# Kernel tuning notes

Hardware: AMD Instinct MI355X
Metric: run time of the kernel (lower is better)

## Reference

```python
"""Two layers of a hybrid chunk-causal streaming-encoder trunk.

Each layer (sandwich RMSNorm around every sub-layer):
  h   = RMSNorm_pre(x)
  u   = h @ W_in                       single combined projection, columns split among head groups
  A   = chunked attention (own chunk + 8 previous chunks) with learned clipped relative-position bias
  Bc  = Conformer conv module (GLU -> causal depthwise conv w=31 -> LayerNorm -> swish)
  C   = chunkwise-recurrent multi-scale retention with swish output gate
  x   = x + RMSNorm_post(concat(A, Bc, C) @ W_out)
  x   = x + RMSNorm_post2(relu(RMSNorm_pre2(x) @ W_up)^2 @ W_down)

Input  x: (BATCH, SEQ, D_MODEL) float32; parameters stacked with a leading DEPTH axis.
Output:   (BATCH, SEQ, D_MODEL).
"""
import jax, jax.numpy as jnp
from jax import lax

D_MODEL = 1024
BATCH = 4
SEQ = 8192
DEPTH = 2

CHUNK = 64
HEAD_DIM = 64
ATT_HEADS = 6
ATT_WIDTH = ATT_HEADS * HEAD_DIM
ATT_LEFT_CHUNKS = 8
ATT_BAND = (ATT_LEFT_CHUNKS + 1) * CHUNK
REL_CLIP = 128
CONV_WIDTH = D_MODEL // 4
CONV_KERNEL = 31
RET_HEADS = 6
RET_WIDTH = RET_HEADS * HEAD_DIM
D_MIX = ATT_WIDTH + CONV_WIDTH + RET_WIDTH
D_IN = 3 * ATT_WIDTH + 2 * CONV_WIDTH + 4 * RET_WIDTH
SPLITS = (ATT_WIDTH, 2 * ATT_WIDTH, 3 * ATT_WIDTH,
          3 * ATT_WIDTH + 2 * CONV_WIDTH,
          3 * ATT_WIDTH + 2 * CONV_WIDTH + RET_WIDTH,
          3 * ATT_WIDTH + 2 * CONV_WIDTH + 2 * RET_WIDTH,
          3 * ATT_WIDTH + 2 * CONV_WIDTH + 3 * RET_WIDTH)
D_FF = 4 * D_MODEL
ROPE_BASE = 10000.0
EPS = 1e-6
NEG_INF = -1e30


def rms_norm(x, g):
    xf = x.astype(jnp.float32)
    y = xf * lax.rsqrt(jnp.mean(xf * xf, axis=-1, keepdims=True) + EPS)
    return (y * g.astype(jnp.float32)).astype(x.dtype)


def layer_norm(x):
    xf = x.astype(jnp.float32)
    mu = jnp.mean(xf, axis=-1, keepdims=True)
    var = jnp.mean(jnp.square(xf - mu), axis=-1, keepdims=True)
    return (xf - mu) * lax.rsqrt(var + EPS)


def chunk_attention(q, k, v, rel_bias):
    """q,k,v: (B,S,ATT_WIDTH); rel_bias: (ATT_HEADS, 2*REL_CLIP+1)."""
    b, s, _ = q.shape
    nc = s // CHUNK
    shp = (b, nc, CHUNK, ATT_HEADS, HEAD_DIM)
    q = q.reshape(shp) * (HEAD_DIM ** -0.5)
    k = k.reshape(shp)
    v = v.reshape(shp)
    pad = ((0, 0), (ATT_LEFT_CHUNKS, 0), (0, 0), (0, 0), (0, 0))
    kp, vp = jnp.pad(k, pad), jnp.pad(v, pad)
    band_idx = jnp.arange(nc)[:, None] + jnp.arange(ATT_LEFT_CHUNKS + 1)[None, :]
    kb = kp[:, band_idx].reshape(b, nc, ATT_BAND, ATT_HEADS, HEAD_DIM)
    vb = vp[:, band_idx].reshape(b, nc, ATT_BAND, ATT_HEADS, HEAD_DIM)
    scores = jnp.einsum('bnqhd,bnkhd->bnhqk', q, kb).astype(jnp.float32)
    qpos = jnp.arange(CHUNK)
    kpos = jnp.arange(ATT_BAND)
    rel = qpos[:, None] + ATT_LEFT_CHUNKS * CHUNK - kpos[None, :]
    rel_idx = jnp.clip(rel, -REL_CLIP, REL_CLIP) + REL_CLIP
    bias = rel_bias[:, rel_idx].astype(jnp.float32)
    key_chunk = jnp.arange(nc)[:, None] + (kpos // CHUNK)[None, :] - ATT_LEFT_CHUNKS
    valid = key_chunk >= 0
    scores = jnp.where(valid[None, :, None, None, :], scores + bias[None, None], NEG_INF)
    p = jax.nn.softmax(scores, axis=-1).astype(v.dtype)
    o = jnp.einsum('bnhqk,bnkhd->bnqhd', p, vb)
    return o.reshape(b, s, ATT_WIDTH)


def conv_module(u, conv_w, conv_b, ln_g, ln_b):
    """u: (B,S,2*CONV_WIDTH) -> (B,S,CONV_WIDTH). Final pointwise projection is W_out."""
    a, gate = jnp.split(u, 2, axis=-1)
    y = a * jax.nn.sigmoid(gate)
    y = jnp.pad(y, ((0, 0), (CONV_KERNEL - 1, 0), (0, 0)))
    y = lax.conv_general_dilated(y, conv_w[:, None, :], (1,), 'VALID',
                                 dimension_numbers=('NWC', 'WIO', 'NWC'),
                                 feature_group_count=CONV_WIDTH) + conv_b
    y = layer_norm(y) * ln_g.astype(jnp.float32) + ln_b.astype(jnp.float32)
    return jax.nn.silu(y).astype(u.dtype)


def rotary(x, pos):
    """x: (B,S,H,D); pos: (S,) float32."""
    half = HEAD_DIM // 2
    inv = 1.0 / (ROPE_BASE ** jnp.linspace(0.0, 1.0, half, dtype=jnp.float32))
    ang = pos[:, None] * inv[None, :]
    cos = jnp.cos(ang)[None, :, None, :]
    sin = jnp.sin(ang)[None, :, None, :]
    x1 = x[..., :half].astype(jnp.float32)
    x2 = x[..., half:].astype(jnp.float32)
    out = jnp.concatenate([x1 * cos - x2 * sin, x2 * cos + x1 * sin], axis=-1)
    return out.astype(x.dtype)


def retention(q, k, v, g):
    """Chunkwise-recurrent multi-scale retention. q,k,v,g: (B,S,RET_WIDTH)."""
    b, s, _ = q.shape
    nc = s // CHUNK
    dt = q.dtype
    pos = jnp.arange(s, dtype=jnp.float32)
    q = rotary(q.reshape(b, s, RET_HEADS, HEAD_DIM), pos)
    k = rotary(k.reshape(b, s, RET_HEADS, HEAD_DIM), pos) * (HEAD_DIM ** -0.5)
    shp = (b, nc, CHUNK, RET_HEADS, HEAD_DIM)
    qc, kc, vc = q.reshape(shp), k.reshape(shp), v.reshape(shp)
    log_g = jnp.log1p(-(2.0 ** (-5.0 - jnp.arange(RET_HEADS, dtype=jnp.float32))))
    idx = jnp.arange(CHUNK, dtype=jnp.float32)
    diff = idx[:, None] - idx[None, :]
    intra = jnp.where(diff >= 0, jnp.exp(jnp.maximum(diff, 0.0) * log_g[:, None, None]), 0.0)
    xi = jnp.exp((idx + 1.0)[None, :] * log_g[:, None]).astype(dt)
    zeta = jnp.exp((CHUNK - 1.0 - idx)[None, :] * log_g[:, None]).astype(dt)
    gamma_c = jnp.exp(CHUNK * log_g).astype(dt)
    sc = jnp.einsum('bnihd,bnjhd->bnhij', qc, kc) * intra.astype(dt)
    y_intra = jnp.einsum('bnhij,bnjhe->bnihe', sc, vc)
    kv = jnp.einsum('bnjhd,hj,bnjhe->nbhde', kc, zeta, vc)

    def step(state, kv_n):
        return state * gamma_c[None, :, None, None] + kv_n, state

    _, state_prev = lax.scan(step, jnp.zeros_like(kv[0]), kv)
    y_cross = jnp.einsum('bnihd,hi,nbhde->bnihe', qc, xi, state_prev)
    y = (y_intra + y_cross).reshape(b, s, RET_HEADS, HEAD_DIM)
    y = layer_norm(y).reshape(b, s, RET_WIDTH)
    return (jax.nn.silu(g.astype(jnp.float32)) * y).astype(dt)


def hybrid_layer(x, g_mix_pre, g_mix_post, g_mlp_pre, g_mlp_post, w_in, rel_bias,
                 conv_w, conv_b, conv_ln_g, conv_ln_b, w_out, w_up, w_down):
    h = rms_norm(x, g_mix_pre)
    u = h @ w_in
    aq, ak, av, cu, rq, rk, rv, rg = jnp.split(u, SPLITS, axis=-1)
    y_att = chunk_attention(aq, ak, av, rel_bias)
    y_conv = conv_module(cu, conv_w, conv_b, conv_ln_g, conv_ln_b)
    y_ret = retention(rq, rk, rv, rg)
    mix = jnp.concatenate([y_att, y_conv, y_ret], axis=-1) @ w_out
    x = x + rms_norm(mix, g_mix_post)
    h = rms_norm(x, g_mlp_pre)
    f = jnp.square(jax.nn.relu(h @ w_up)) @ w_down
    return x + rms_norm(f, g_mlp_post)


def setup_inputs(seed: int = 0) -> dict:
    key = jax.random.key(seed)
    ks = jax.random.split(key, 16)
    f32 = jnp.float32

    def nrm(k, shape, scale):
        return jax.random.normal(k, shape, f32) * scale

    def gain(k, shape):
        return 1.0 + nrm(k, shape, 0.02)

    return {
        "x": nrm(ks[0], (BATCH, SEQ, D_MODEL), 1.0),
        "norm_mix_pre": gain(ks[1], (DEPTH, D_MODEL)),
        "norm_mix_post": gain(ks[2], (DEPTH, D_MODEL)),
        "norm_mlp_pre": gain(ks[3], (DEPTH, D_MODEL)),
        "norm_mlp_post": gain(ks[4], (DEPTH, D_MODEL)),
        "w_in": nrm(ks[5], (DEPTH, D_MODEL, D_IN), D_MODEL ** -0.5),
        "attn_rel_bias": nrm(ks[6], (DEPTH, ATT_HEADS, 2 * REL_CLIP + 1), 0.5),
        "conv_w": nrm(ks[7], (DEPTH, CONV_KERNEL, CONV_WIDTH), CONV_KERNEL ** -0.5),
        "conv_b": nrm(ks[8], (DEPTH, CONV_WIDTH), 0.02),
        "conv_ln_g": gain(ks[9], (DEPTH, CONV_WIDTH)),
        "conv_ln_b": nrm(ks[10], (DEPTH, CONV_WIDTH), 0.02),
        "w_out": nrm(ks[11], (DEPTH, D_MIX, D_MODEL), D_MIX ** -0.5),
        "w_up": nrm(ks[12], (DEPTH, D_MODEL, D_FF), D_MODEL ** -0.5),
        "w_down": nrm(ks[13], (DEPTH, D_FF, D_MODEL), D_FF ** -0.5),
    }


def reference(x, norm_mix_pre, norm_mix_post, norm_mlp_pre, norm_mlp_post, w_in,
              attn_rel_bias, conv_w, conv_b, conv_ln_g, conv_ln_b, w_out, w_up, w_down):
    for l in range(DEPTH):
        x = hybrid_layer(x, norm_mix_pre[l], norm_mix_post[l], norm_mlp_pre[l], norm_mlp_post[l],
                         w_in[l], attn_rel_bias[l], conv_w[l], conv_b[l], conv_ln_g[l],
                         conv_ln_b[l], w_out[l], w_up[l], w_down[l])
    return x
```

## Files before the change

kernel.hip:

```cpp
#include <hip/hip_runtime.h>
#include <hip/hip_cooperative_groups.h>
#include <cstdio>
#include <cstdint>
#include <cmath>
namespace cg = cooperative_groups;
namespace pg8 {
#define PG8_LAS __attribute__((address_space(3)))
typedef unsigned short bf16_t;
typedef short bf16x8 __attribute__((ext_vector_type(8)));
typedef float f32x4 __attribute__((ext_vector_type(4)));
typedef unsigned u32x4 __attribute__((ext_vector_type(4)));
constexpr int BM = 256, BK = 64, HALF = 128, HTB = HALF * BK * 2  , STAGE_BYTES = 8 * HTB, NXCD = 8, WGM = 8;

__host__ __device__ __forceinline__ int lds_byte(int r, int c) { const int st = (r >> 4) * 2 + (c >> 5), rr = r & 15, cc = c & 31, ob = rr * 64 + cc * 2; return st * 1024 + (ob ^ (((ob >> 9) & 1) << 5)); }
__host__ __device__ __forceinline__ void stage_rc(int b, int& R, int& C) { const int st = b / 1024, sb = b % 1024, swz = sb ^ (((sb >> 9) & 1) << 5); R = (st >> 1) * 16 + swz / 64; C = (st & 1) * 32 + (swz % 64) / 2; }
__host__ __device__ __forceinline__ int perm32(int rho) { const int n = rho >> 4, i = rho & 15; return 8 * (i >> 2) + 4 * n + (i & 3); }

struct Unit { int pm, pn; };
struct Gemm { const bf16_t* A; const bf16_t* Bt; int M, N, K; };

struct StaticOrder {
    int nM, nN, nwg, G, c;
    __host__ __device__ void init(int M, int N, int G_, int c_) { nM = M / BM; nN = N / BM; nwg = nM * nN; G = G_; c = c_; }
    __host__ __device__ bool next(int i, Unit& u) const {
        const long L = (long)i * G + c; if (L >= nwg) return false;
        int wgid = (int)L; { const int q = nwg / NXCD, r = nwg % NXCD, xcd = wgid % NXCD, off = wgid / NXCD; wgid = (xcd < r ? xcd * (q + 1) : r * (q + 1) + (xcd - r) * q) + off; }
        const int nig = WGM * nN, gid = wgid / nig, fm = gid * WGM, gsz = (nM - fm) < WGM ? (nM - fm) : WGM;
        u.pm = fm + ((wgid % nig) % gsz); u.pn = (wgid % nig) / gsz; return true;
    }
    __device__ __forceinline__ void a_ready(const Unit&) const {}
    __device__ __forceinline__ void done(const Unit&) const {}
};


__device__ __forceinline__ unsigned cvt_pk_bf16(float lo, float hi) { unsigned r; asm volatile("v_cvt_pk_bf16_f32 %0, %1, %2" : "=v"(r) : "v"(lo), "v"(hi)); return r; }
struct EpiOut {
    static constexpr bool PERM = true, AFTER_DRAIN = false;
    bf16_t* O; int ldc; int act;
    __device__ __forceinline__ void operator()(const f32x4 (&acc)[2][2][4][2], const Unit& u, int wr, int wc, int fr, int fq) const {
        const int row0 = u.pm * BM + wr * 64 + fr; const int col0 = u.pn * BM + wc * 32 + 8 * fq;
#pragma unroll
        for (int ai = 0; ai < 2; ++ai)
#pragma unroll
            for (int m = 0; m < 4; ++m) { bf16_t* rowp = O + (size_t)(row0 + ai * HALF + m * 16) * ldc + col0;
#pragma unroll
                for (int bj = 0; bj < 2; ++bj) { f32x4 v0 = acc[ai][bj][m][0], v1 = acc[ai][bj][m][1];
                    if (act) {
#pragma unroll
                        for (int e = 0; e < 4; ++e) { float a = fmaxf(v0[e], 0.f), b = fmaxf(v1[e], 0.f); v0[e] = a * a; v1[e] = b * b; } }
                    u32x4 w; w.x = cvt_pk_bf16(v0[0], v0[1]); w.y = cvt_pk_bf16(v0[2], v0[3]); w.z = cvt_pk_bf16(v1[0], v1[1]); w.w = cvt_pk_bf16(v1[2], v1[3]);
                    *(u32x4*)(rowp + bj * HALF) = w; } }
    }
};

template <class Epi, class Sched, bool ALIGN_EPI = false, bool SP2 = false>
__device__ __forceinline__ void gemm_phase(PG8_LAS unsigned char* lds, const Gemm g, const Sched& S, const Epi& E) {
    const int tid = threadIdx.x, wid = __builtin_amdgcn_readfirstlane(tid >> 6), lane = tid & 63, wr = wid >> 2, wc = wid & 3, fr = lane & 15, fq = lane >> 4;
    const int K = g.K, nt = K / BK;
    unsigned voffA[2], voffB[2];
#pragma unroll
    for (int i = 0; i < 2; ++i) { int R, C; stage_rc(tid * 16 + i * 8192, R, C); const int Rb = Epi::PERM ? ((R & ~31) + perm32(R & 31)) : R;
        voffA[i] = (unsigned)(R * K + C) * 2u; voffB[i] = (unsigned)(Rb * K + C) * 2u; }
    const size_t kstep = (size_t)(BK * 2);
    const size_t hstep = (size_t)HALF * K * 2;
    const size_t tstep = 2 * hstep;
    const unsigned ldsw = (unsigned)wid * 1024u;
    const int aoff = lds_byte(wr * 64 + fr, fq * 8), boff = lds_byte(wc * 32 + fr, fq * 8);
#define PG8_SA(b, h) (((b) * 2 + (h)) * HTB)
#define PG8_SB(b, h) ((4 + (b) * 2 + (h)) * HTB)
#define PG8_STAGE(bufoff, gbase, voff) do { _Pragma("unroll") for (int _i = 0; _i < 2; ++_i) \
        __builtin_amdgcn_global_load_lds((const unsigned*)((const char*)(gbase) + (voff)[_i]), (PG8_LAS unsigned*)(lds + (bufoff) + ldsw + _i * 8192), 16, 0, 0); } while (0)
#define PG8_LDA(dst, b, h) do { _Pragma("unroll") for (int m = 0; m < 4; ++m) _Pragma("unroll") for (int k = 0; k < 2; ++k) dst[m][k] = *(const PG8_LAS bf16x8*)(lds + PG8_SA(b, h) + aoff + m * 2048 + k * 1024); } while (0)
#define PG8_LDB(dst, b, h) do { _Pragma("unroll") for (int n = 0; n < 2; ++n) _Pragma("unroll") for (int k = 0; k < 2; ++k) dst[n][k] = *(const PG8_LAS bf16x8*)(lds + PG8_SB(b, h) + boff + n * 2048 + k * 1024); } while (0)
#define PG8_MMA(ai, bj, At, Bt) do { __builtin_amdgcn_s_setprio(1); _Pragma("unroll") for (int m = 0; m < 4; ++m) _Pragma("unroll") for (int n = 0; n < 2; ++n) _Pragma("unroll") for (int k = 0; k < 2; ++k) \
        acc[ai][bj][m][n] = __builtin_amdgcn_mfma_f32_16x16x32_bf16(Bt[n][k], At[m][k], acc[ai][bj][m][n], 0, 0, 0); __builtin_amdgcn_s_setprio(0); } while (0)
#define PG8_WAIT_V(n) asm volatile("s_waitcnt vmcnt(" #n ")" ::: "memory")
#define PG8_WAIT_L(n) asm volatile("s_waitcnt lgkmcnt(" #n ")" ::: "memory")
#define PG8_BAR __builtin_amdgcn_s_barrier()
#define PG8_SCHED __builtin_amdgcn_sched_barrier(0)
    Unit cur, nxt; int ui = 0;
    if (!S.next(0, cur)) return;
    f32x4 acc[2][2][4][2];
#pragma unroll
    for (int a = 0; a < 2; ++a)
#pragma unroll
        for (int b = 0; b < 2; ++b)
#pragma unroll
            for (int m = 0; m < 4; ++m)
#pragma unroll
                for (int n = 0; n < 2; ++n) acc[a][b][m][n] = (f32x4){0.f, 0.f, 0.f, 0.f};
    bf16x8 At[4][2], B0[2][2], B1[2][2];
    const char* cA = (const char*)g.A + (size_t)cur.pm * tstep; const char* cB = (const char*)g.Bt + (size_t)cur.pn * tstep;
    S.a_ready(cur);
    if constexpr (SP2) {
        PG8_STAGE(PG8_SB(0, 0), cB, voffB); PG8_STAGE(PG8_SB(0, 1), cB + hstep, voffB); PG8_STAGE(PG8_SA(0, 0), cA, voffA); PG8_STAGE(PG8_SA(0, 1), cA + hstep, voffA);
        if (wr == 1) PG8_BAR;
        PG8_WAIT_V(2); PG8_BAR;
        PG8_STAGE(PG8_SB(1, 0), cB + kstep, voffB); PG8_STAGE(PG8_SA(1, 0), cA + kstep, voffA); PG8_STAGE(PG8_SB(1, 1), cB + hstep + kstep, voffB);
        PG8_WAIT_V(6); PG8_BAR;
    } else {
        PG8_STAGE(PG8_SB(0, 0), cB, voffB); PG8_STAGE(PG8_SA(0, 0), cA, voffA); PG8_STAGE(PG8_SB(0, 1), cB + hstep, voffB); PG8_STAGE(PG8_SA(0, 1), cA + hstep, voffA);
        if (wr == 1) PG8_BAR;
        PG8_WAIT_V(4); PG8_BAR;
        PG8_STAGE(PG8_SB(1, 0), cB + kstep, voffB); PG8_STAGE(PG8_SA(1, 0), cA + kstep, voffA); PG8_STAGE(PG8_SB(1, 1), cB + hstep + kstep, voffB);
        PG8_WAIT_V(6); PG8_BAR;
    }
    for (;;) {
        const bool has_next = S.next(ui + 1, nxt);
        const char* nA = has_next ? (const char*)g.A + (size_t)nxt.pm * tstep : cA; const char* nB = has_next ? (const char*)g.Bt + (size_t)nxt.pn * tstep : cB;
        for (int t = 0; t < nt; t += 2) {
            const bool last = (t == nt - 2);
            const char* a1 = cA + (size_t)(t + 1) * kstep;
            const char* a2 = last ? nA : cA + (size_t)(t + 2) * kstep; const char* b2 = last ? nB : cB + (size_t)(t + 2) * kstep;
            const char* a3 = a2 + kstep; const char* b3 = b2 + kstep;
            if (last && has_next) S.a_ready(nxt);
            if constexpr (SP2) {
            PG8_LDB(B0, 0, 0); PG8_LDB(B1, 0, 1); PG8_SCHED; PG8_LDA(At, 0, 0); PG8_STAGE(PG8_SA(1, 1), a1 + hstep, voffA);
            PG8_WAIT_V(8); PG8_WAIT_L(0); PG8_BAR; PG8_MMA(0, 0, At, B0); PG8_MMA(0, 1, At, B1); PG8_BAR; PG8_SCHED;
            PG8_LDA(At, 0, 1); PG8_STAGE(PG8_SB(0, 0), b2, voffB); PG8_STAGE(PG8_SB(0, 1), b2 + hstep, voffB); PG8_STAGE(PG8_SA(0, 0), a2, voffA);
            PG8_WAIT_V(8); PG8_WAIT_L(0); PG8_BAR; PG8_MMA(1, 0, At, B0); PG8_MMA(1, 1, At, B1); PG8_BAR; PG8_SCHED;
            PG8_LDB(B0, 1, 0); PG8_LDB(B1, 1, 1); PG8_SCHED; PG8_LDA(At, 1, 0); PG8_STAGE(PG8_SA(0, 1), a2 + hstep, voffA);
            PG8_WAIT_V(8); PG8_WAIT_L(0); PG8_BAR; PG8_MMA(0, 0, At, B0); PG8_MMA(0, 1, At, B1); PG8_BAR; PG8_SCHED;
            PG8_LDA(At, 1, 1); PG8_STAGE(PG8_SB(1, 0), b3, voffB); PG8_STAGE(PG8_SB(1, 1), b3 + hstep, voffB); PG8_STAGE(PG8_SA(1, 0), a3, voffA);
            PG8_WAIT_V(8); PG8_WAIT_L(0); PG8_BAR; PG8_MMA(1, 0, At, B0); PG8_MMA(1, 1, At, B1); PG8_BAR; PG8_SCHED;
            } else {
            PG8_LDB(B0, 0, 0); PG8_SCHED; PG8_LDA(At, 0, 0); PG8_STAGE(PG8_SA(1, 1), a1 + hstep, voffA);
            PG8_WAIT_L(8); PG8_BAR; PG8_WAIT_L(0); PG8_MMA(0, 0, At, B0); PG8_BAR; PG8_SCHED;
            PG8_LDB(B1, 0, 1); PG8_STAGE(PG8_SB(0, 0), b2, voffB);
            PG8_BAR; PG8_WAIT_L(0); PG8_MMA(0, 1, At, B1); PG8_BAR;
            PG8_LDA(At, 0, 1); PG8_STAGE(PG8_SA(0, 0), a2, voffA);
            PG8_BAR; PG8_WAIT_L(0); PG8_MMA(1, 0, At, B0); PG8_BAR; PG8_SCHED;
            PG8_STAGE(PG8_SB(0, 1), b2 + hstep, voffB);
            PG8_WAIT_V(6); PG8_BAR; PG8_MMA(1, 1, At, B1); PG8_BAR;
            PG8_LDB(B0, 1, 0); PG8_SCHED; PG8_LDA(At, 1, 0); PG8_STAGE(PG8_SA(0, 1), a2 + hstep, voffA);
            PG8_WAIT_L(8); PG8_BAR; PG8_WAIT_L(0); PG8_MMA(0, 0, At, B0); PG8_BAR; PG8_SCHED;
            PG8_LDB(B1, 1, 1); PG8_STAGE(PG8_SB(1, 0), b3, voffB);
            PG8_BAR; PG8_WAIT_L(0); PG8_MMA(0, 1, At, B1); PG8_BAR;
            PG8_LDA(At, 1, 1); PG8_STAGE(PG8_SA(1, 0), a3, voffA);
            PG8_BAR; PG8_WAIT_L(0); PG8_MMA(1, 0, At, B0); PG8_BAR; PG8_SCHED;
            PG8_STAGE(PG8_SB(1, 1), b3 + hstep, voffB);
            PG8_WAIT_V(6); PG8_BAR; PG8_MMA(1, 1, At, B1); PG8_BAR;
            }
        }
        if constexpr (ALIGN_EPI) { if (wr == 0) PG8_BAR; }
        if constexpr (!Epi::AFTER_DRAIN) { E(acc, cur, wr, wc, fr, fq); S.done(cur); }
        if (!has_next) break;
#pragma unroll
        for (int a = 0; a < 2; ++a)
#pragma unroll
            for (int b = 0; b < 2; ++b)
#pragma unroll
                for (int m = 0; m < 4; ++m)
#pragma unroll
                    for (int n = 0; n < 2; ++n) acc[a][b][m][n] = (f32x4){0.f, 0.f, 0.f, 0.f};
        cur = nxt; cA = nA; cB = nB; ++ui;
        if constexpr (ALIGN_EPI) { if (wr == 1) PG8_BAR; }
    }
    PG8_WAIT_V(0);
    if constexpr (!ALIGN_EPI) { if (wr == 0) PG8_BAR; }
    PG8_BAR;
    if constexpr (Epi::AFTER_DRAIN) { E.fused(acc, cur, wr, wc, fr, fq, lds, wid, lane); S.done(cur); }
#undef PG8_SA
#undef PG8_SB
#undef PG8_STAGE
#undef PG8_LDA
#undef PG8_LDB
#undef PG8_MMA
#undef PG8_WAIT_V
#undef PG8_WAIT_L
#undef PG8_BAR
#undef PG8_SCHED
}
}

#define LAS __attribute__((address_space(3)))
typedef unsigned short bf16;
typedef short bf16x8 __attribute__((ext_vector_type(8)));
typedef float f32x4 __attribute__((ext_vector_type(4)));
typedef unsigned u32x4 __attribute__((ext_vector_type(4)));
typedef unsigned u32x2 __attribute__((ext_vector_type(2)));
constexpr int NWAVES = 8, NT = 512;
constexpr int BATCH = 4, SEQ = 8192, DM = 1024, M = BATCH * SEQ, DEPTH = 2;
constexpr int NC = SEQ / 64, AH = 6, RH = 6, CW = 256, CK = 31;
constexpr int DIN = 3200, DINP = 3328, DFF = 4096;
constexpr int U_AQ = 0, U_AK = 384, U_AV = 768, U_CA = 1152, U_CG = 1408, U_RQ = 1664, U_RK = 2048, U_RV = 2432, U_RG = 2816;
constexpr int Y_ATT = 0, Y_CONV = 384, Y_RET = 640;
constexpr float EPS = 1e-6f, LOG2E = 1.4426950408889634f;
constexpr size_t MiB = 1u << 20;
constexpr size_t WS_ROPE = 1 * MiB;
constexpr size_t WS_WIN = 4 * MiB;
constexpr size_t WS_WOUT = 17 * MiB;
constexpr size_t WS_WUP = 21 * MiB;
constexpr size_t WS_WDN = 37 * MiB;
constexpr size_t WS_H = 54 * MiB;
constexpr size_t WS_MIX = 118 * MiB;
constexpr size_t WS_KV = 118 * MiB;
constexpr size_t WS_ST = 182 * MiB;
constexpr size_t WS_U = 240 * MiB;
constexpr size_t WS_YMIX = 448 * MiB;
constexpr size_t WS_F1 = 240 * MiB;
constexpr size_t WS_END = 512 * MiB;
constexpr int LDS_BYTES = 147456;

__device__ __forceinline__ float bflo(unsigned w) { return __uint_as_float(w << 16); }
__device__ __forceinline__ float bfhi(unsigned w) { return __uint_as_float(w & 0xffff0000u); }
__device__ __forceinline__ unsigned pk2(float lo, float hi) { return pg8::cvt_pk_bf16(lo, hi); }
__device__ __forceinline__ float wave_sum(float v) {
#pragma unroll
    for (int o = 1; o < 64; o <<= 1) v += __shfl_xor(v, o);
    return v;
}
__device__ __forceinline__ float fexp2(float x) { return __builtin_amdgcn_exp2f(x); }
__device__ __forceinline__ float sigmoidf_(float x) { return __builtin_amdgcn_rcpf(1.f + fexp2(-x * LOG2E)); }
#define LDS_BARRIER() do { asm volatile("s_waitcnt lgkmcnt(0)" ::: "memory"); __builtin_amdgcn_s_barrier(); asm volatile("" ::: "memory"); } while (0)
#define MFMA16(a, b, c) __builtin_amdgcn_mfma_f32_16x16x32_bf16((a), (b), (c), 0, 0, 0)

struct Args {
    const float* x; const float* g_mix_pre; const float* g_mix_post; const float* g_mlp_pre; const float* g_mlp_post;
    const float* w_in; const float* rel_bias; const float* conv_w; const float* conv_b; const float* conv_ln_g; const float* conv_ln_b;
    const float* w_out; const float* w_up; const float* w_down;
    float* out; unsigned char* ws;
    int ph_lo, ph_hi;
};

__device__ __forceinline__ void transpose_item(const float* W, int K, int N, bf16* WT, LAS float* scr, int item, int lane) {
    const int nblk = N / 32, kb = item / nblk, nb = item % nblk, k0 = 64 * kb, n0 = 32 * nb;
#pragma unroll 8
    for (int i = 0; i < 32; ++i) { const int kk = 2 * i + (lane >> 5); scr[kk * 33 + (lane & 31)] = W[(size_t)(k0 + kk) * N + n0 + (lane & 31)]; }
    asm volatile("s_waitcnt lgkmcnt(0)" ::: "memory");
    const int c = lane & 7;
#pragma unroll
    for (int j = 0; j < 4; ++j) { const int n = (lane >> 3) + 8 * j; const LAS float* s = scr + (8 * c) * 33 + n;
        u32x4 o; o.x = pk2(s[0 * 33], s[1 * 33]); o.y = pk2(s[2 * 33], s[3 * 33]); o.z = pk2(s[4 * 33], s[5 * 33]); o.w = pk2(s[6 * 33], s[7 * 33]);
        *(u32x4*)(WT + (size_t)(n0 + n) * K + k0 + 8 * c) = o; }
    asm volatile("s_waitcnt lgkmcnt(0)" ::: "memory");
}
__device__ __forceinline__ void rms_row_to_bf16(const float* xrow, const float* g, bf16* orow, int lane) {
    const f32x4* xr = (const f32x4*)xrow + lane; const f32x4* gr = (const f32x4*)g + lane;
    f32x4 v[4]; float s = 0.f;
#pragma unroll
    for (int j = 0; j < 4; ++j) { v[j] = xr[64 * j]; s += (v[j].x * v[j].x + v[j].y * v[j].y) + (v[j].z * v[j].z + v[j].w * v[j].w); }
    const float r = rsqrtf(wave_sum(s) * (1.f / DM) + EPS);
    u32x2* o8 = (u32x2*)orow + lane;
#pragma unroll
    for (int j = 0; j < 4; ++j) { const f32x4 gg = gr[64 * j]; u32x2 w; w.x = pk2(v[j].x * r * gg.x, v[j].y * r * gg.y); w.y = pk2(v[j].z * r * gg.z, v[j].w * r * gg.w); o8[64 * j] = w; }
}
__device__ __forceinline__ void prologue(const Args& a, LAS unsigned char* lds, int gw, int NGW, int wave, int lane) {
    unsigned char* ws = a.ws;
    LAS float* scr = (LAS float*)(lds + wave * 16384);
    constexpr int I_IN = (DM / 64) * (DIN / 32), I_OUT = (DM / 64) * (DM / 32), I_UP = (DM / 64) * (DFF / 32), I_DN = (DFF / 64) * (DM / 32);
    constexpr int PER_L = I_IN + I_OUT + I_UP + I_DN;
    for (int it = gw; it < DEPTH * PER_L; it += NGW) {
        const int l = it / PER_L; int r = it % PER_L;
        if (r < I_IN) { transpose_item(a.w_in + (size_t)l * DM * DIN, DM, DIN, (bf16*)(ws + WS_WIN) + (size_t)l * DINP * DM, scr, r, lane); continue; } r -= I_IN;
        if (r < I_OUT) { transpose_item(a.w_out + (size_t)l * DM * DM, DM, DM, (bf16*)(ws + WS_WOUT) + (size_t)l * DM * DM, scr, r, lane); continue; } r -= I_OUT;
        if (r < I_UP) { transpose_item(a.w_up + (size_t)l * DM * DFF, DM, DFF, (bf16*)(ws + WS_WUP) + (size_t)l * DFF * DM, scr, r, lane); continue; } r -= I_UP;
        transpose_item(a.w_down + (size_t)l * DFF * DM, DFF, DM, (bf16*)(ws + WS_WDN) + (size_t)l * DM * DFF, scr, r, lane);
    }
    for (int i = gw * 64 + lane; i < DEPTH * 16384; i += NGW * 64) { const int l = i / 16384, r = i % 16384;
        ((u32x4*)((bf16*)(ws + WS_WIN) + ((size_t)l * DINP + DIN) * DM))[r] = (u32x4){0u, 0u, 0u, 0u}; }
    float* ct = (float*)(ws + WS_ROPE); float* st = ct + SEQ * 32;
    for (int i = gw * 64 + lane; i < SEQ * 32; i += NGW * 64) { const int s = i >> 5, k = i & 31;
        const float lin = (k == 31) ? 1.0f : (float)k * (1.0f / 31.0f); const float invf = 1.0f / exp2f(lin * 13.287712379549449f); const float ang = (float)s * invf; double t = (double)ang * 0.15915494309189535; t -= rint(t); const float tf = (float)t;
        ct[i] = __builtin_amdgcn_cosf(tf); st[i] = __builtin_amdgcn_sinf(tf); }
    for (int m = gw; m < M; m += NGW) rms_row_to_bf16(a.x + (size_t)m * DM, a.g_mix_pre, (bf16*)(ws + WS_H) + (size_t)m * DM, lane);
}

__device__ __forceinline__ void ephase(const float* xold, const bf16* y, const float* ga, const float* gb, float* xout, bf16* hout, int gw, int NGW, int lane) {
    for (int m = gw; m < M; m += NGW) {
        const f32x4* xr = (const f32x4*)(xold + (size_t)m * DM) + lane; const u32x2* yr = (const u32x2*)(y + (size_t)m * DM) + lane;
        f32x4 xv[4], yv[4]; float s = 0.f;
#pragma unroll
        for (int j = 0; j < 4; ++j) { xv[j] = xr[64 * j]; const u32x2 w = yr[64 * j]; yv[j] = (f32x4){bflo(w.x), bfhi(w.x), bflo(w.y), bfhi(w.y)};
            s += (yv[j].x * yv[j].x + yv[j].y * yv[j].y) + (yv[j].z * yv[j].z + yv[j].w * yv[j].w); }
        const float r1 = rsqrtf(wave_sum(s) * (1.f / DM) + EPS); float s2 = 0.f;
        f32x4* xo = (f32x4*)(xout + (size_t)m * DM) + lane;
#pragma unroll
        for (int j = 0; j < 4; ++j) { const f32x4 gg = ((const f32x4*)ga)[lane + 64 * j]; xv[j] = xv[j] + yv[j] * r1 * gg; xo[64 * j] = xv[j];
            s2 += (xv[j].x * xv[j].x + xv[j].y * xv[j].y) + (xv[j].z * xv[j].z + xv[j].w * xv[j].w); }
        if (gb) { const float r2 = rsqrtf(wave_sum(s2) * (1.f / DM) + EPS); u32x2* ho = (u32x2*)(hout + (size_t)m * DM) + lane;
#pragma unroll
            for (int j = 0; j < 4; ++j) { const f32x4 gg = ((const f32x4*)gb)[lane + 64 * j]; u32x2 w; w.x = pk2(xv[j].x * r2 * gg.x, xv[j].y * r2 * gg.y); w.y = pk2(xv[j].z * r2 * gg.z, xv[j].w * r2 * gg.w); ho[64 * j] = w; } }
    }
}

constexpr int VTS = 72;
__device__ __forceinline__ void scatter8(LAS bf16* T, int row0, int col, u32x4 v) {
    T[(row0 + 0) * VTS + col] = (bf16)(v.x & 0xffffu); T[(row0 + 1) * VTS + col] = (bf16)(v.x >> 16);
    T[(row0 + 2) * VTS + col] = (bf16)(v.y & 0xffffu); T[(row0 + 3) * VTS + col] = (bf16)(v.y >> 16);
    T[(row0 + 4) * VTS + col] = (bf16)(v.z & 0xffffu); T[(row0 + 5) * VTS + col] = (bf16)(v.z >> 16);
    T[(row0 + 6) * VTS + col] = (bf16)(v.w & 0xffffu); T[(row0 + 7) * VTS + col] = (bf16)(v.w >> 16);
}
__device__ __forceinline__ bf16x8 ld_tr_pair(const LAS bf16* T, int row, int col_lo, int col_hi) {
    const u32x2 lo = *(const LAS u32x2*)(T + row * VTS + col_lo), hi = *(const LAS u32x2*)(T + row * VTS + col_hi);
    const u32x4 w = (u32x4){lo.x, lo.y, hi.x, hi.y}; return __builtin_bit_cast(bf16x8, w);
}
__device__ __forceinline__ bf16x8 pack_p(const f32x4 a, const f32x4 b) {
    const u32x4 w = (u32x4){pk2(a[0], a[1]), pk2(a[2], a[3]), pk2(b[0], b[1]), pk2(b[2], b[3])}; return __builtin_bit_cast(bf16x8, w);
}
__device__ __forceinline__ void attn_unit(LAS unsigned char* lds, const bf16* u, const float* relb, bf16* ymix, int b, int n, int hp, int tid, int wid, int lane) {
    const int fr = lane & 15, fq = lane >> 4;
    LAS bf16* Vt0 = (LAS bf16*)lds;
    LAS float* bl = (LAS float*)(lds + 2 * 128 * VTS * 2);
    const int hl = wid >> 2, qg = wid & 3, head = 2 * hp + hl;
    const size_t tok_q = (size_t)b * SEQ + n * 64 + qg * 16 + fr;
    const int c0 = n >= 8 ? 0 : 8 - n;
    const int key = tid >> 3, d0 = (tid & 7) * 16;
    const bf16* vsrc = u + ((size_t)b * SEQ + (size_t)(n + c0 - 8) * 64 + key) * DINP + U_AV + (2 * hp) * 64 + d0;
    const bf16* ksrc = u + ((size_t)b * SEQ + (size_t)(n + c0 - 8) * 64 + fr) * DINP + U_AK + head * 64 + 8 * fq;
    u32x4 v0 = *(const u32x4*)vsrc, v1 = *(const u32x4*)(vsrc + 8);
    bf16x8 Kc[4][2];
#pragma unroll
    for (int kt = 0; kt < 4; ++kt)
#pragma unroll
        for (int ks = 0; ks < 2; ++ks) Kc[kt][ks] = *(const bf16x8*)(ksrc + (size_t)kt * 16 * DINP + ks * 32);
    bf16x8 Qb[2];
#pragma unroll
    for (int ks = 0; ks < 2; ++ks) Qb[ks] = *(const bf16x8*)(u + tok_q * DINP + U_AQ + head * 64 + ks * 32 + 8 * fq);
    LDS_BARRIER();
    for (int i = tid; i < 2 * 257; i += NT) { const int h2 = i / 257, k = i % 257; bl[h2 * 260 + k] = relb[(2 * hp + h2) * 257 + k]; }
    float m_run = -1e30f, l_run = 0.f; f32x4 O[4];
#pragma unroll
    for (int dt = 0; dt < 4; ++dt) O[dt] = (f32x4){0.f, 0.f, 0.f, 0.f};
    for (int c = c0; c <= 8; ++c) {
        LAS bf16* Vt = Vt0 + (c & 1) * 128 * VTS;
        scatter8(Vt, d0, key, v0); scatter8(Vt, d0 + 8, key, v1);
        f32x4 st[4];
#pragma unroll
        for (int kt = 0; kt < 4; ++kt) { st[kt] = (f32x4){0.f, 0.f, 0.f, 0.f};
#pragma unroll
            for (int ks = 0; ks < 2; ++ks) st[kt] = MFMA16(Kc[kt][ks], Qb[ks], st[kt]); }
        if (c < 8) { vsrc += (size_t)64 * DINP; ksrc += (size_t)64 * DINP;
            v0 = *(const u32x4*)vsrc; v1 = *(const u32x4*)(vsrc + 8);
#pragma unroll
            for (int kt = 0; kt < 4; ++kt)
#pragma unroll
                for (int ks = 0; ks < 2; ++ks) Kc[kt][ks] = *(const bf16x8*)(ksrc + (size_t)kt * 16 * DINP + ks * 32); }
        LDS_BARRIER();
        float mx = -1e30f;
        if (c >= 6) { const int relbase = (qg * 16 + fr) + 64 * (8 - c);
#pragma unroll
            for (int kt = 0; kt < 4; ++kt)
#pragma unroll
                for (int r = 0; r < 4; ++r) { const int rel = relbase - (kt * 16 + 4 * fq + r); const int idx = (rel < 128 ? rel : 128) + 128;
                    const float sv = st[kt][r] * 0.125f + bl[hl * 260 + idx]; st[kt][r] = sv; mx = fmaxf(mx, sv); }
        } else { const float bc = bl[hl * 260 + 256];
#pragma unroll
            for (int kt = 0; kt < 4; ++kt)
#pragma unroll
                for (int r = 0; r < 4; ++r) { const float sv = st[kt][r] * 0.125f + bc; st[kt][r] = sv; mx = fmaxf(mx, sv); } }
        mx = fmaxf(mx, __shfl_xor(mx, 16)); mx = fmaxf(mx, __shfl_xor(mx, 32));
        const float m_new = fmaxf(m_run, mx), alpha = fexp2((m_run - m_new) * LOG2E); float psum = 0.f;
        const float mb = m_new * LOG2E;
#pragma unroll
        for (int kt = 0; kt < 4; ++kt)
#pragma unroll
            for (int r = 0; r < 4; ++r) { const float p = fexp2(st[kt][r] * LOG2E - mb); st[kt][r] = p; psum += p; }
        psum += __shfl_xor(psum, 16); psum += __shfl_xor(psum, 32);
        l_run = l_run * alpha + psum; m_run = m_new;
#pragma unroll
        for (int dt = 0; dt < 4; ++dt) O[dt] = O[dt] * alpha;
#pragma unroll
        for (int kk = 0; kk < 2; ++kk) { const bf16x8 pb = pack_p(st[2 * kk], st[2 * kk + 1]);
#pragma unroll
            for (int dt = 0; dt < 4; ++dt) { const bf16x8 Va = ld_tr_pair(Vt, hl * 64 + dt * 16 + fr, 32 * kk + 4 * fq, 32 * kk + 16 + 4 * fq); O[dt] = MFMA16(Va, pb, O[dt]); } }
    }
    const float inv = 1.f / l_run;
#pragma unroll
    for (int dt = 0; dt < 4; ++dt) { u32x2 w; w.x = pk2(O[dt][0] * inv, O[dt][1] * inv); w.y = pk2(O[dt][2] * inv, O[dt][3] * inv);
        *(u32x2*)(ymix + tok_q * DM + Y_ATT + head * 64 + dt * 16 + 4 * fq) = w; }
}

__device__ __forceinline__ void conv_unit(LAS unsigned char* lds, const bf16* u, const float* cw, const float* cb, const float* lng, const float* lnb, bf16* ymix, int b, int n, int tid, int wid, int lane) {
    LAS float* yb = (LAS float*)lds;
    __syncthreads();
    for (int i = tid; i < 94 * 32; i += NT) { const int tt = i >> 5, cgp = i & 31; const int t = n * 64 - 30 + tt;
        f32x4 o0 = (f32x4){0.f, 0.f, 0.f, 0.f}, o1 = o0;
        if (t >= 0) { const bf16* src = u + ((size_t)b * SEQ + t) * DINP + U_CA + cgp * 8; const u32x4 av = *(const u32x4*)src, gv = *(const u32x4*)(src + CW);
            o0 = (f32x4){bflo(av.x) * sigmoidf_(bflo(gv.x)), bfhi(av.x) * sigmoidf_(bfhi(gv.x)), bflo(av.y) * sigmoidf_(bflo(gv.y)), bfhi(av.y) * sigmoidf_(bfhi(gv.y))};
            o1 = (f32x4){bflo(av.z) * sigmoidf_(bflo(gv.z)), bfhi(av.z) * sigmoidf_(bfhi(gv.z)), bflo(av.w) * sigmoidf_(bflo(gv.w)), bfhi(av.w) * sigmoidf_(bfhi(gv.w))}; }
        *(LAS f32x4*)(yb + tt * 256 + cgp * 8) = o0; *(LAS f32x4*)(yb + tt * 256 + cgp * 8 + 4) = o1; }
    __syncthreads();
    const int ch = tid & 255, half = tid >> 8;
    float w[CK];
#pragma unroll
    for (int j = 0; j < CK; ++j) w[j] = cw[j * CW + ch];
    float acc[32]; const float bias = cb[ch];
    { float yv[62];
#pragma unroll
      for (int r = 0; r < 62; ++r) yv[r] = yb[(half * 32 + r) * 256 + ch];
#pragma unroll
      for (int i = 0; i < 32; ++i) { float sacc = bias;
#pragma unroll
          for (int j = 0; j < CK; ++j) sacc += w[j] * yv[i + j];
          acc[i] = sacc; } }
    __syncthreads();
#pragma unroll
    for (int i = 0; i < 32; ++i) yb[(half * 32 + i) * 256 + ch] = acc[i];
    __syncthreads();
    const f32x4 gg = ((const f32x4*)lng)[lane], bb = ((const f32x4*)lnb)[lane];
    f32x4 v[8]; float sm[8], sq[8];
#pragma unroll
    for (int k = 0; k < 8; ++k) { v[k] = *(const LAS f32x4*)(yb + (wid * 8 + k) * 256 + 4 * lane); sm[k] = (v[k].x + v[k].y) + (v[k].z + v[k].w); }
#pragma unroll
    for (int o = 1; o < 64; o <<= 1)
#pragma unroll
        for (int k = 0; k < 8; ++k) sm[k] += __shfl_xor(sm[k], o);
#pragma unroll
    for (int k = 0; k < 8; ++k) { v[k] = v[k] - sm[k] * (1.f / 256.f); sq[k] = (v[k].x * v[k].x + v[k].y * v[k].y) + (v[k].z * v[k].z + v[k].w * v[k].w); }
#pragma unroll
    for (int o = 1; o < 64; o <<= 1)
#pragma unroll
        for (int k = 0; k < 8; ++k) sq[k] += __shfl_xor(sq[k], o);
#pragma unroll
    for (int k = 0; k < 8; ++k) { const int t = wid * 8 + k; const float rstd = rsqrtf(sq[k] * (1.f / 256.f) + EPS);
        f32x4 y = v[k] * rstd * gg + bb; y = (f32x4){y.x * sigmoidf_(y.x), y.y * sigmoidf_(y.y), y.z * sigmoidf_(y.z), y.w * sigmoidf_(y.w)};
        u32x2 o; o.x = pk2(y.x, y.y); o.y = pk2(y.z, y.w);
        *(u32x2*)(ymix + ((size_t)b * SEQ + n * 64 + t) * DM + Y_CONV + 4 * lane) = o; }
}

__device__ __forceinline__ float ret_logg2(int h) { return log2f(1.f - exp2f(-5.f - (float)h)); }
__device__ __forceinline__ void rope8(const u32x4 a, const u32x4 c, const float* ct, const float* st, int pos, int dg, float scale, float (&o1)[8], float (&o2)[8]) {
    const f32x4 c0 = *(const f32x4*)(ct + pos * 32 + dg * 8), c1 = *(const f32x4*)(ct + pos * 32 + dg * 8 + 4);
    const f32x4 s0 = *(const f32x4*)(st + pos * 32 + dg * 8), s1 = *(const f32x4*)(st + pos * 32 + dg * 8 + 4);
    const float x1[8] = {bflo(a.x), bfhi(a.x), bflo(a.y), bfhi(a.y), bflo(a.z), bfhi(a.z), bflo(a.w), bfhi(a.w)};
    const float x2[8] = {bflo(c.x), bfhi(c.x), bflo(c.y), bfhi(c.y), bflo(c.z), bfhi(c.z), bflo(c.w), bfhi(c.w)};
    const float cs[8] = {c0.x, c0.y, c0.z, c0.w, c1.x, c1.y, c1.z, c1.w}, sn[8] = {s0.x, s0.y, s0.z, s0.w, s1.x, s1.y, s1.z, s1.w};
#pragma unroll
    for (int e = 0; e < 8; ++e) { o1[e] = (x1[e] * cs[e] - x2[e] * sn[e]) * scale; o2[e] = (x2[e] * cs[e] + x1[e] * sn[e]) * scale; }
}
__device__ __forceinline__ bf16x8 pack8(const float (&o)[8]) { const u32x4 w = (u32x4){pk2(o[0], o[1]), pk2(o[2], o[3]), pk2(o[4], o[5]), pk2(o[6], o[7])}; return __builtin_bit_cast(bf16x8, w); }
__device__ __forceinline__ void stage_vt(LAS bf16* Vt, const bf16* u, size_t tok0, int tid) {
    for (int i = tid; i < 64 * 48; i += NT) { const int j = i / 48, cg8 = i % 48; const u32x4 v = *(const u32x4*)(u + (tok0 + j) * DINP + U_RV + cg8 * 8); scatter8(Vt, cg8 * 8, j, v); }
}
__device__ __forceinline__ void retkv_unit(LAS unsigned char* lds, const bf16* u, const float* ct, const float* st, float* kv, int b, int n, int tid, int wid, int lane) {
    const int fr = lane & 15, fq = lane >> 4;
    LAS bf16* Vt = (LAS bf16*)lds; LAS bf16* Kt = Vt + 384 * VTS;
    const size_t tok0 = (size_t)b * SEQ + n * 64;
    __syncthreads();
    stage_vt(Vt, u, tok0, tid);
    for (int i = tid; i < 64 * 24; i += NT) { const int j = i / 24, r = i % 24, h = r >> 2, dg = r & 3;
        const bf16* src = u + (tok0 + j) * DINP + U_RK + h * 64 + dg * 8; const u32x4 a = *(const u32x4*)src, c = *(const u32x4*)(src + 32);
        float o1[8], o2[8]; rope8(a, c, ct, st, n * 64 + j, dg, 0.125f * fexp2((float)(63 - j) * ret_logg2(h)), o1, o2);
        const u32x4 w1 = (u32x4){pk2(o1[0], o1[1]), pk2(o1[2], o1[3]), pk2(o1[4], o1[5]), pk2(o1[6], o1[7])}, w2 = (u32x4){pk2(o2[0], o2[1]), pk2(o2[2], o2[3]), pk2(o2[4], o2[5]), pk2(o2[6], o2[7])};
        scatter8(Kt, h * 64 + dg * 8, j, w1); scatter8(Kt, h * 64 + 32 + dg * 8, j, w2); }
    __syncthreads();
    for (int t = wid; t < 24; t += NWAVES) { const int h = t >> 2, et = t & 3;
        bf16x8 Va[2];
#pragma unroll
        for (int ks = 0; ks < 2; ++ks) Va[ks] = *(const LAS bf16x8*)(Vt + (h * 64 + et * 16 + fr) * VTS + ks * 32 + 8 * fq);
        float* dst = kv + (((size_t)b * NC + n) * RH + h) * 4096;
#pragma unroll
        for (int dt = 0; dt < 4; ++dt) { f32x4 acc = (f32x4){0.f, 0.f, 0.f, 0.f};
#pragma unroll
            for (int ks = 0; ks < 2; ++ks) { const bf16x8 Kb = *(const LAS bf16x8*)(Kt + (h * 64 + dt * 16 + fr) * VTS + ks * 32 + 8 * fq); acc = MFMA16(Va[ks], Kb, acc); }
#pragma unroll
            for (int r = 0; r < 4; ++r) dst[(et * 16 + 4 * fq + r) * 64 + dt * 16 + fr] = acc[r]; }
    }
}
__device__ __forceinline__ void scan_phase(const float* kv, bf16* state, int gtid, int gthreads) {
    for (int g = gtid; g < BATCH * RH * 4096; g += gthreads) { const int ed = g & 4095, bh = g >> 12, h = bh % RH, b = bh / RH;
        const float gc = fexp2(64.f * ret_logg2(h)); float S = 0.f;
#pragma unroll 8
        for (int n = 0; n < NC; ++n) { const size_t idx = (((size_t)b * NC + n) * RH + h) * 4096 + ed; const float v = kv[idx]; state[idx] = (bf16)(pk2(S, 0.f) & 0xffffu); S = S * gc + v; }
    }
}
__device__ __forceinline__ void retout_unit(LAS unsigned char* lds, const bf16* u, const float* ct, const float* st, const bf16* state, bf16* ymix, int b, int n, int tid, int wid, int lane) {
    const int fr = lane & 15, fq = lane >> 4;
    LAS bf16* Vt = (LAS bf16*)lds;
    const size_t tok0 = (size_t)b * SEQ + n * 64;
    __syncthreads();
    stage_vt(Vt, u, tok0, tid);
    __syncthreads();
    for (int t = wid; t < 24; t += NWAVES) { const int h = t >> 2, ig = t & 3; const float lg2 = ret_logg2(h);
        const size_t tok_i = tok0 + ig * 16 + fr;
        bf16x8 Qb[2];
        { const bf16* src = u + tok_i * DINP + U_RQ + h * 64 + fq * 8; const u32x4 a = *(const u32x4*)src, c = *(const u32x4*)(src + 32);
          float o1[8], o2[8]; rope8(a, c, ct, st, n * 64 + ig * 16 + fr, fq, 1.f, o1, o2); Qb[0] = pack8(o1); Qb[1] = pack8(o2); }
        f32x4 y[4];
        const bf16* sp = state + (((size_t)b * NC + n) * RH + h) * 4096;
        const float xi = fexp2((float)(ig * 16 + fr + 1) * lg2);
#pragma unroll
        for (int et = 0; et < 4; ++et) { y[et] = (f32x4){0.f, 0.f, 0.f, 0.f};
#pragma unroll
            for (int ks = 0; ks < 2; ++ks) { const bf16x8 Sa = *(const bf16x8*)(sp + (et * 16 + fr) * 64 + ks * 32 + 8 * fq); y[et] = MFMA16(Sa, Qb[ks], y[et]); }
            y[et] = y[et] * xi; }
        f32x4 sc[4];
#pragma unroll
        for (int jt = 0; jt < 4; ++jt) { sc[jt] = (f32x4){0.f, 0.f, 0.f, 0.f};
            if (jt <= ig) {
                const bf16* src = u + (tok0 + jt * 16 + fr) * DINP + U_RK + h * 64 + fq * 8; const u32x4 a = *(const u32x4*)src, c = *(const u32x4*)(src + 32);
                float o1[8], o2[8]; rope8(a, c, ct, st, n * 64 + jt * 16 + fr, fq, 0.125f, o1, o2);
                sc[jt] = MFMA16(pack8(o1), Qb[0], sc[jt]); sc[jt] = MFMA16(pack8(o2), Qb[1], sc[jt]);
#pragma unroll
                for (int r = 0; r < 4; ++r) { const int dlt = (ig * 16 + fr) - (jt * 16 + 4 * fq + r); sc[jt][r] = dlt >= 0 ? sc[jt][r] * fexp2((float)dlt * lg2) : 0.f; }
            } }
#pragma unroll
        for (int kk = 0; kk < 2; ++kk) { const bf16x8 pb = pack_p(sc[2 * kk], sc[2 * kk + 1]);
#pragma unroll
            for (int et = 0; et < 4; ++et) { const bf16x8 Va = ld_tr_pair(Vt, h * 64 + et * 16 + fr, 32 * kk + 4 * fq, 32 * kk + 16 + 4 * fq); y[et] = MFMA16(Va, pb, y[et]); } }
        float s = 0.f;
#pragma unroll
        for (int et = 0; et < 4; ++et) s += (y[et][0] + y[et][1]) + (y[et][2] + y[et][3]);
        s += __shfl_xor(s, 16); s += __shfl_xor(s, 32);
        const float mean = s * (1.f / 64.f); float q = 0.f;
#pragma unroll
        for (int et = 0; et < 4; ++et) { y[et] = y[et] - mean; q += (y[et][0] * y[et][0] + y[et][1] * y[et][1]) + (y[et][2] * y[et][2] + y[et][3] * y[et][3]); }
        q += __shfl_xor(q, 16); q += __shfl_xor(q, 32);
        const float rstd = rsqrtf(q * (1.f / 64.f) + EPS);
#pragma unroll
        for (int et = 0; et < 4; ++et) { const u32x2 gw2 = *(const u32x2*)(u + tok_i * DINP + U_RG + h * 64 + et * 16 + 4 * fq);
            const float g0 = bflo(gw2.x), g1 = bfhi(gw2.x), g2 = bflo(gw2.y), g3 = bfhi(gw2.y);
            u32x2 o; o.x = pk2(g0 * sigmoidf_(g0) * y[et][0] * rstd, g1 * sigmoidf_(g1) * y[et][1] * rstd); o.y = pk2(g2 * sigmoidf_(g2) * y[et][2] * rstd, g3 * sigmoidf_(g3) * y[et][3] * rstd);
            *(u32x2*)(ymix + tok_i * DM + Y_RET + h * 64 + et * 16 + 4 * fq) = o; }
    }
}

#define XB_TMO      128
#define XB_XCNT(j)  (256  + 64 * (j))
#define XB_XSUB(j)  (1280 + 64 * (j))
#define XB_XGEN(j)  (2304 + 64 * (j))
#define XB_TOP      3328
#define XB_TOPGEN   3392
#define XCD_BAR_WORDS 3456
#define XB_SPIN_CAP (1u << 18)

__device__ __forceinline__ unsigned xb_ld(unsigned* p)              { return __hip_atomic_load(p, __ATOMIC_RELAXED, __HIP_MEMORY_SCOPE_AGENT); }
__device__ __forceinline__ unsigned xb_add(unsigned* p, unsigned v) { return __hip_atomic_fetch_add(p, v, __ATOMIC_RELAXED, __HIP_MEMORY_SCOPE_AGENT); }
__device__ __forceinline__ unsigned xb_xcc_id() { return (unsigned)__builtin_amdgcn_s_getreg((3 << 11) | 20) & 0xFu; }
#define XB_SPIN(cond, bar) do { unsigned _sp = 0; while (cond) { __builtin_amdgcn_s_sleep(1); \
    if ((++_sp & 255u) == 0u) { if (xb_ld(&(bar)[XB_TMO])) break; if (_sp > XB_SPIN_CAP) { atomicAdd(&(bar)[XB_TMO], 1u); break; } } } } while (0)

struct XcdBarrier {
    unsigned* bar; unsigned x;
    volatile LAS unsigned* st;
};

__device__ __forceinline__ XcdBarrier xcd_barrier_post(unsigned* bar, volatile LAS unsigned* st) {
    XcdBarrier b; b.bar = bar; b.x = xb_xcc_id(); b.st = st;
    if (threadIdx.x == 0) (void)xb_add(&bar[XB_XCNT(b.x)], 1u);
    return b;
}
__device__ __forceinline__ void xcd_barrier_complete(unsigned* bar, unsigned x, unsigned& nloc, unsigned& nx) {
    const unsigned G = gridDim.x * gridDim.y * gridDim.z;
    unsigned sum, cnt, mine, sp = 0u;
    for (;;) {
        sum = 0u; cnt = 0u; mine = 0u;
#pragma unroll
        for (unsigned j = 0; j < 16; ++j) { const unsigned c = xb_ld(&bar[XB_XCNT(j)]); sum += c; cnt += (c > 0u) ? 1u : 0u; mine = (j == x) ? c : mine; }
        if (sum == G) break;
        __builtin_amdgcn_s_sleep(1);
        if ((++sp & 255u) == 0u) { if (xb_ld(&bar[XB_TMO])) break; if (sp > XB_SPIN_CAP) { atomicAdd(&bar[XB_TMO], 1u); break; } }
    }
    nloc = mine > 0u ? mine : 1u; nx = cnt > 0u ? cnt : 1u;
}

__device__ __forceinline__ void xcd_barrier(const XcdBarrier& b) {
    asm volatile("s_waitcnt vmcnt(0)" ::: "memory");
    __syncthreads();
    if (threadIdx.x == 0) {
        unsigned* bar = b.bar;
        __builtin_amdgcn_s_waitcnt(0);
        unsigned nloc = b.st[0], nx = b.st[1];
        if (nloc == 0u) { xcd_barrier_complete(bar, b.x, nloc, nx); b.st[0] = nloc; b.st[1] = nx; }
        const unsigned old = xb_add(&bar[XB_XSUB(b.x)], 1u);
        const unsigned gen = old / nloc;
        if (old + 1u == (gen + 1u) * nloc) {
            __builtin_amdgcn_fence(__ATOMIC_RELEASE, "agent");
            asm volatile("s_waitcnt vmcnt(0)" ::: "memory");
            const unsigned og = xb_add(&bar[XB_TOP], 1u);
            const unsigned tg = og / nx;
            if (og + 1u == (tg + 1u) * nx) xb_add(&bar[XB_TOPGEN], 1u);
            else XB_SPIN(xb_ld(&bar[XB_TOPGEN]) == tg, bar);
            __builtin_amdgcn_fence(__ATOMIC_ACQUIRE, "agent");
            xb_add(&bar[XB_XGEN(b.x)], 1u);
            asm volatile("s_waitcnt vmcnt(0)" ::: "memory");
        } else {
            XB_SPIN(xb_ld(&bar[XB_XGEN(b.x)]) == gen, bar);
            __builtin_amdgcn_fence(__ATOMIC_ACQUIRE, "agent");
            asm volatile("s_waitcnt vmcnt(0)" ::: "memory");
        }
    }
    __syncthreads();
}

#ifndef PROBE
#define PROBE 0
#endif
#define REP(bit) for (int rep_ = 0; rep_ < ((PROBE & (bit)) ? 2 : 1); ++rep_)
constexpr int N_PHASES = 1 + 9 * DEPTH;
#define IN(k) (lo <= (k) && (k) < hi)
#ifdef NO_SYNC
#define SEAM(k) do { } while (0)
#else
#define SEAM(k) do { if (lo <= (k) && (k) + 1 < hi) { REP(32) { xcd_barrier(bar); } } } while (0)
#endif
template <int l> __device__ __forceinline__ void layer_phases(const Args& a, LAS unsigned char* lds, const XcdBarrier& bar, int lo, int hi, int tid, int lane, int wid, int G, int bx, int gw, int NGW) {
    unsigned char* ws = a.ws;
    bf16* Hb = (bf16*)(ws + WS_H); bf16* MIXb = (bf16*)(ws + WS_MIX); bf16* Ub = (bf16*)(ws + WS_U); bf16* YM = (bf16*)(ws + WS_YMIX); bf16* F1 = (bf16*)(ws + WS_F1);
    float* KV = (float*)(ws + WS_KV); bf16* STt = (bf16*)(ws + WS_ST);
    const float* ct = (const float*)(ws + WS_ROPE); const float* st = ct + SEQ * 32;
        const int pb = 1 + 9 * l;
        if (IN(pb + 0)) {
#ifndef NO_GEMM
            const pg8::Gemm g{Hb, (const bf16*)(ws + WS_WIN) + (size_t)l * DINP * DM, M, DINP, DM}; const pg8::EpiOut E{Ub, DINP, 0};
            pg8::StaticOrder S; S.init(M, DINP, G, bx);
            REP(128) pg8::gemm_phase<pg8::EpiOut, pg8::StaticOrder, true, true>(lds, g, S, E);
#endif
        }
        SEAM(pb + 0);
        if (IN(pb + 1)) {
            const float* relb = a.rel_bias + (size_t)l * AH * 257;
            for (int it = bx; it < 1536 + 512 + 512; it += G) {
                if (it < 1536) {
#ifndef NO_ATTN
                    const int hp = it % 3, bn = it / 3; REP(1) attn_unit(lds, Ub, relb, YM, bn / NC, bn % NC, hp, tid, wid, lane);
#endif
                } else if (it < 2048) {
#ifndef NO_CONV
                    const int bn = it - 1536; REP(2) conv_unit(lds, Ub, a.conv_w + (size_t)l * CK * CW, a.conv_b + l * CW, a.conv_ln_g + l * CW, a.conv_ln_b + l * CW, YM, bn / NC, bn % NC, tid, wid, lane);
#endif
                } else {
#ifndef NO_RETKV
                    const int bn = it - 2048; REP(4) retkv_unit(lds, Ub, ct, st, KV, bn / NC, bn % NC, tid, wid, lane);
#endif
                }
            }
        }
        SEAM(pb + 1);
        if (IN(pb + 2)) REP(8) scan_phase(KV, STt, bx * NT + tid, G * NT);
        SEAM(pb + 2);
        if (IN(pb + 3)) {
#ifndef NO_RETOUT
            REP(16) for (int it = bx; it < 512; it += G) retout_unit(lds, Ub, ct, st, STt, YM, it / NC, it % NC, tid, wid, lane);
#endif
        }
        SEAM(pb + 3);
        if (IN(pb + 4)) {
#ifndef NO_GEMM
            const pg8::Gemm g{YM, (const bf16*)(ws + WS_WOUT) + (size_t)l * DM * DM, M, DM, DM}; const pg8::EpiOut E{MIXb, DM, 0};
            pg8::StaticOrder S; S.init(M, DM, G, bx);
            REP(128) pg8::gemm_phase<pg8::EpiOut, pg8::StaticOrder, true, true>(lds, g, S, E);
#endif
        }
        SEAM(pb + 4);
        if (IN(pb + 5)) ephase(l == 0 ? a.x : a.out, MIXb, a.g_mix_post + l * DM, a.g_mlp_pre + l * DM, a.out, Hb, gw, NGW, lane);
        SEAM(pb + 5);
        if (IN(pb + 6)) {
#ifndef NO_GEMM
            const pg8::Gemm g{Hb, (const bf16*)(ws + WS_WUP) + (size_t)l * DFF * DM, M, DFF, DM}; const pg8::EpiOut E{F1, DFF, 1};
            pg8::StaticOrder S; S.init(M, DFF, G, bx);
            REP(128) pg8::gemm_phase<pg8::EpiOut, pg8::StaticOrder, true, true>(lds, g, S, E);
#endif
        }
        SEAM(pb + 6);
        if (IN(pb + 7)) {
#ifndef NO_GEMM
            const pg8::Gemm g{F1, (const bf16*)(ws + WS_WDN) + (size_t)l * DM * DFF, M, DM, DFF}; const pg8::EpiOut E{MIXb, DM, 0};
            pg8::StaticOrder S; S.init(M, DM, G, bx);
            REP(128) pg8::gemm_phase<pg8::EpiOut, pg8::StaticOrder, true, true>(lds, g, S, E);
#endif
        }
        SEAM(pb + 7);
        if (IN(pb + 8)) ephase(a.out, MIXb, a.g_mlp_post + l * DM, (l + 1 < DEPTH) ? a.g_mix_pre + (l + 1) * DM : nullptr, a.out, Hb, gw, NGW, lane);
        SEAM(pb + 8);
    }
__global__ void __launch_bounds__(NT, 2) fwd_kernel(Args a) {
    extern __shared__ __attribute__((aligned(16))) unsigned char lds_raw[];
    LAS unsigned char* lds = (LAS unsigned char*)lds_raw;
    const int tid = threadIdx.x, lane = tid & 63, wid = __builtin_amdgcn_readfirstlane(tid >> 6);
    const int G = gridDim.x, bx = blockIdx.x;
    const int gw = bx * NWAVES + wid, NGW = G * NWAVES;
    unsigned char* ws = a.ws;
    bf16* Hb = (bf16*)(ws + WS_H); bf16* MIXb = (bf16*)(ws + WS_MIX); bf16* Ub = (bf16*)(ws + WS_U); bf16* YM = (bf16*)(ws + WS_YMIX); bf16* F1 = (bf16*)(ws + WS_F1);
    float* KV = (float*)(ws + WS_KV); bf16* STt = (bf16*)(ws + WS_ST);
    const float* ct = (const float*)(ws + WS_ROPE); const float* st = ct + SEQ * 32;
    const int lo = a.ph_lo, hi = a.ph_hi;
    volatile LAS unsigned* stw = (volatile LAS unsigned*)(lds + 131072 + 64);
    unsigned* barw = (unsigned*)ws;
    if (tid < 2) stw[tid] = 0u;
    if (bx == 0) for (int i = tid; i < XCD_BAR_WORDS; i += NT) barw[i] = 0u;
    __syncthreads();
    if (IN(0)) REP(64) prologue(a, lds, gw, NGW, wid, lane);
    __syncthreads(); cg::this_grid().sync();
    const XcdBarrier bar = xcd_barrier_post(barw, stw);
    layer_phases<0>(a, lds, bar, lo, hi, tid, lane, wid, G, bx, gw, NGW);
    layer_phases<1>(a, lds, bar, lo, hi, tid, lane, wid, G, bx, gw, NGW);
}
#undef IN
#undef SEAM


#ifndef MULTI_LAUNCH
#define MULTI_LAUNCH 0
#endif
extern "C" void kernel_launch(void* const* d_in, const int* in_sizes, int n_in, void* d_out, int out_size, void* d_ws, size_t ws_size, hipStream_t stream) {
    static int grid = 0;
    if (grid == 0) {
        if (n_in != 14 || in_sizes[0] != M * DM || out_size != M * DM || ws_size < WS_END) { fprintf(stderr, "kernel_launch: unexpected shapes: n_in %d in0 %d out %d ws %zu\n", n_in, n_in > 0 ? in_sizes[0] : -1, out_size, ws_size); grid = -1; return; }
        int dev = 0, cus = 0, per_cu = 0;
        hipGetDevice(&dev); hipDeviceGetAttribute(&cus, hipDeviceAttributeMultiprocessorCount, dev);
        if (hipFuncSetAttribute((const void*)fwd_kernel, hipFuncAttributeMaxDynamicSharedMemorySize, LDS_BYTES) != hipSuccess) { fprintf(stderr, "kernel_launch: hipFuncSetAttribute failed\n"); grid = -1; return; }
        if (hipOccupancyMaxActiveBlocksPerMultiprocessor(&per_cu, (const void*)fwd_kernel, NT, LDS_BYTES) != hipSuccess || per_cu < 1) { fprintf(stderr, "kernel_launch: occupancy query says %d\n", per_cu); per_cu = 1; }
        (void)hipGetLastError();
        grid = cus * 1;
        fprintf(stderr, "kernel_launch: cus %d per_cu %d grid %d\n", cus, per_cu, grid);
    }
    if (grid < 0) return;
    Args a{};
    a.x = (const float*)d_in[0]; a.g_mix_pre = (const float*)d_in[1]; a.g_mix_post = (const float*)d_in[2]; a.g_mlp_pre = (const float*)d_in[3]; a.g_mlp_post = (const float*)d_in[4];
    a.w_in = (const float*)d_in[5]; a.rel_bias = (const float*)d_in[6]; a.conv_w = (const float*)d_in[7]; a.conv_b = (const float*)d_in[8]; a.conv_ln_g = (const float*)d_in[9]; a.conv_ln_b = (const float*)d_in[10];
    a.w_out = (const float*)d_in[11]; a.w_up = (const float*)d_in[12]; a.w_down = (const float*)d_in[13];
    a.out = (float*)d_out; a.ws = (unsigned char*)d_ws;
#if MULTI_LAUNCH
    for (int ph = 0; ph < N_PHASES; ++ph) { a.ph_lo = ph; a.ph_hi = ph + 1; hipLaunchKernelGGL(fwd_kernel, dim3(grid), dim3(NT), LDS_BYTES, stream, a); }
#else
    a.ph_lo = 0; a.ph_hi = N_PHASES;
    void* args[] = {&a};
    hipError_t e = hipLaunchCooperativeKernel((const void*)fwd_kernel, dim3(grid), dim3(NT), args, LDS_BYTES, stream);
    if (e != hipSuccess) fprintf(stderr, "cooperative launch failed: %s (grid %d)\n", hipGetErrorString(e), grid);
#endif
}
```

Measured before the change: 2.544 ms.

## Fuse RoPE into input GEMM epilogue and restructure attention, retention, scan phases

The retention q/k columns are permuted during weight transposition so the W_in GEMM epilogue can apply RoPE, plus the 1/8 key scale, directly. This removes the per-use rope8 work in retkv and retout. Attention now stages K through double-buffered LDS with prefetch, folds LOG2E into scores, and rescales the running max lazily using a ballot threshold. RetKV moves into its own phase ahead of a combined scan/attention/conv phase, with XCD-aware attention ordering and a blocked scan. The changes add more LDS use and phase restructuring, and the lazy rescale changes numerics slightly.

```diff
diff --git a/kernel.hip b/kernel.hip
--- a/kernel.hip
+++ b/kernel.hip
@@ -37,17 +37,22 @@
 struct EpiOut {
     static constexpr bool PERM = true, AFTER_DRAIN = false;
     bf16_t* O; int ldc; int act;
+    const float* ct; const float* st; int rope_lo, rope_hi, rope_k, seq;
     __device__ __forceinline__ void operator()(const f32x4 (&acc)[2][2][4][2], const Unit& u, int wr, int wc, int fr, int fq) const {
         const int row0 = u.pm * BM + wr * 64 + fr; const int col0 = u.pn * BM + wc * 32 + 8 * fq;
 #pragma unroll
         for (int ai = 0; ai < 2; ++ai)
 #pragma unroll
-            for (int m = 0; m < 4; ++m) { bf16_t* rowp = O + (size_t)(row0 + ai * HALF + m * 16) * ldc + col0;
+            for (int m = 0; m < 4; ++m) { const int row = row0 + ai * HALF + m * 16; bf16_t* rowp = O + (size_t)row * ldc + col0;
 #pragma unroll
                 for (int bj = 0; bj < 2; ++bj) { f32x4 v0 = acc[ai][bj][m][0], v1 = acc[ai][bj][m][1];
-                    if (act) {
+                    if (act == 1) {
 #pragma unroll
                         for (int e = 0; e < 4; ++e) { float a = fmaxf(v0[e], 0.f), b = fmaxf(v1[e], 0.f); v0[e] = a * a; v1[e] = b * b; } }
+                    if (act == 2) { const int cb = u.pn * BM + wc * 32 + bj * HALF;
+                        if (cb >= rope_lo && cb < rope_hi) { const int pos = row % seq, g = ((col0 + bj * HALF) & 63) >> 3;
+                            const f32x4 c = *(const f32x4*)(ct + pos * 32 + 4 * g), sn = *(const f32x4*)(st + pos * 32 + 4 * g); const float sc = cb >= rope_k ? 0.125f : 1.f;
+                            const f32x4 x1 = v0, x2 = v1; v0 = (x1 * c - x2 * sn) * sc; v1 = (x2 * c + x1 * sn) * sc; } }
                     u32x4 w; w.x = cvt_pk_bf16(v0[0], v0[1]); w.y = cvt_pk_bf16(v0[2], v0[3]); w.z = cvt_pk_bf16(v1[0], v1[1]); w.w = cvt_pk_bf16(v1[2], v1[3]);
                     *(u32x4*)(rowp + bj * HALF) = w; } }
     }
@@ -223,7 +228,7 @@
     int ph_lo, ph_hi;
 };
 
-__device__ __forceinline__ void transpose_item(const float* W, int K, int N, bf16* WT, LAS float* scr, int item, int lane) {
+template <bool ROPEPERM> __device__ __forceinline__ void transpose_item(const float* W, int K, int N, bf16* WT, LAS float* scr, int item, int lane) {
     const int nblk = N / 32, kb = item / nblk, nb = item % nblk, k0 = 64 * kb, n0 = 32 * nb;
 #pragma unroll 8
     for (int i = 0; i < 32; ++i) { const int kk = 2 * i + (lane >> 5); scr[kk * 33 + (lane & 31)] = W[(size_t)(k0 + kk) * N + n0 + (lane & 31)]; }
@@ -232,7 +237,8 @@
 #pragma unroll
     for (int j = 0; j < 4; ++j) { const int n = (lane >> 3) + 8 * j; const LAS float* s = scr + (8 * c) * 33 + n;
         u32x4 o; o.x = pk2(s[0 * 33], s[1 * 33]); o.y = pk2(s[2 * 33], s[3 * 33]); o.z = pk2(s[4 * 33], s[5 * 33]); o.w = pk2(s[6 * 33], s[7 * 33]);
-        *(u32x4*)(WT + (size_t)(n0 + n) * K + k0 + 8 * c) = o; }
+        int nr = n0 + n; if (ROPEPERM && nr >= U_RQ && nr < U_RV) { const int d = nr & 63; nr = (nr & ~63) + (d < 32 ? 8 * (d >> 2) + (d & 3) : 8 * ((d - 32) >> 2) + 4 + (d & 3)); }
+        *(u32x4*)(WT + (size_t)nr * K + k0 + 8 * c) = o; }
     asm volatile("s_waitcnt lgkmcnt(0)" ::: "memory");
 }
 __device__ __forceinline__ void rms_row_to_bf16(const float* xrow, const float* g, bf16* orow, int lane) {
@@ -252,10 +258,10 @@
     constexpr int PER_L = I_IN + I_OUT + I_UP + I_DN;
     for (int it = gw; it < DEPTH * PER_L; it += NGW) {
         const int l = it / PER_L; int r = it % PER_L;
-        if (r < I_IN) { transpose_item(a.w_in + (size_t)l * DM * DIN, DM, DIN, (bf16*)(ws + WS_WIN) + (size_t)l * DINP * DM, scr, r, lane); continue; } r -= I_IN;
-        if (r < I_OUT) { transpose_item(a.w_out + (size_t)l * DM * DM, DM, DM, (bf16*)(ws + WS_WOUT) + (size_t)l * DM * DM, scr, r, lane); continue; } r -= I_OUT;
-        if (r < I_UP) { transpose_item(a.w_up + (size_t)l * DM * DFF, DM, DFF, (bf16*)(ws + WS_WUP) + (size_t)l * DFF * DM, scr, r, lane); continue; } r -= I_UP;
-        transpose_item(a.w_down + (size_t)l * DFF * DM, DFF, DM, (bf16*)(ws + WS_WDN) + (size_t)l * DM * DFF, scr, r, lane);
+        if (r < I_IN) { transpose_item<true>(a.w_in + (size_t)l * DM * DIN, DM, DIN, (bf16*)(ws + WS_WIN) + (size_t)l * DINP * DM, scr, r, lane); continue; } r -= I_IN;
+        if (r < I_OUT) { transpose_item<false>(a.w_out + (size_t)l * DM * DM, DM, DM, (bf16*)(ws + WS_WOUT) + (size_t)l * DM * DM, scr, r, lane); continue; } r -= I_OUT;
+        if (r < I_UP) { transpose_item<false>(a.w_up + (size_t)l * DM * DFF, DM, DFF, (bf16*)(ws + WS_WUP) + (size_t)l * DFF * DM, scr, r, lane); continue; } r -= I_UP;
+        transpose_item<false>(a.w_down + (size_t)l * DFF * DM, DFF, DM, (bf16*)(ws + WS_WDN) + (size_t)l * DM * DFF, scr, r, lane);
     }
     for (int i = gw * 64 + lane; i < DEPTH * 16384; i += NGW * 64) { const int l = i / 16384, r = i % 16384;
         ((u32x4*)((bf16*)(ws + WS_WIN) + ((size_t)l * DINP + DIN) * DM))[r] = (u32x4){0u, 0u, 0u, 0u}; }
@@ -298,73 +304,76 @@
 __device__ __forceinline__ bf16x8 pack_p(const f32x4 a, const f32x4 b) {
     const u32x4 w = (u32x4){pk2(a[0], a[1]), pk2(a[2], a[3]), pk2(b[0], b[1]), pk2(b[2], b[3])}; return __builtin_bit_cast(bf16x8, w);
 }
+constexpr int KLS = 136;
 __device__ __forceinline__ void attn_unit(LAS unsigned char* lds, const bf16* u, const float* relb, bf16* ymix, int b, int n, int hp, int tid, int wid, int lane) {
     const int fr = lane & 15, fq = lane >> 4;
     LAS bf16* Vt0 = (LAS bf16*)lds;
-    LAS float* bl = (LAS float*)(lds + 2 * 128 * VTS * 2);
+    LAS bf16* Kl0 = (LAS bf16*)(lds + 2 * 128 * VTS * 2);
+    LAS float* bl = (LAS float*)(lds + 2 * 128 * VTS * 2 + 2 * 64 * KLS * 2);
     const int hl = wid >> 2, qg = wid & 3, head = 2 * hp + hl;
     const size_t tok_q = (size_t)b * SEQ + n * 64 + qg * 16 + fr;
     const int c0 = n >= 8 ? 0 : 8 - n;
-    const int key = tid >> 3, d0 = (tid & 7) * 16;
-    const bf16* vsrc = u + ((size_t)b * SEQ + (size_t)(n + c0 - 8) * 64 + key) * DINP + U_AV + (2 * hp) * 64 + d0;
-    const bf16* ksrc = u + ((size_t)b * SEQ + (size_t)(n + c0 - 8) * 64 + fr) * DINP + U_AK + head * 64 + 8 * fq;
+    const int kkey = tid >> 3, kd0 = (tid & 7) * 16;
+    const size_t ktok0 = (size_t)b * SEQ + (size_t)(n + c0 - 8) * 64;
+    const bf16* vsrc = u + (ktok0 + lane) * DINP + U_AV + (2 * hp) * 64 + 16 * wid;
+    const bf16* ksrc = u + (ktok0 + kkey) * DINP + U_AK + (2 * hp) * 64 + kd0;
     u32x4 v0 = *(const u32x4*)vsrc, v1 = *(const u32x4*)(vsrc + 8);
-    bf16x8 Kc[4][2];
-#pragma unroll
-    for (int kt = 0; kt < 4; ++kt)
-#pragma unroll
-        for (int ks = 0; ks < 2; ++ks) Kc[kt][ks] = *(const bf16x8*)(ksrc + (size_t)kt * 16 * DINP + ks * 32);
+    u32x4 k0 = *(const u32x4*)ksrc, k1 = *(const u32x4*)(ksrc + 8);
+    u32x4 v0n = v0, v1n = v1, k0n = k0, k1n = k1;
+    if (c0 < 8) { vsrc += (size_t)64 * DINP; ksrc += (size_t)64 * DINP;
+        v0n = *(const u32x4*)vsrc; v1n = *(const u32x4*)(vsrc + 8); k0n = *(const u32x4*)ksrc; k1n = *(const u32x4*)(ksrc + 8); }
     bf16x8 Qb[2];
 #pragma unroll
     for (int ks = 0; ks < 2; ++ks) Qb[ks] = *(const bf16x8*)(u + tok_q * DINP + U_AQ + head * 64 + ks * 32 + 8 * fq);
     LDS_BARRIER();
-    for (int i = tid; i < 2 * 257; i += NT) { const int h2 = i / 257, k = i % 257; bl[h2 * 260 + k] = relb[(2 * hp + h2) * 257 + k]; }
+    for (int i = tid; i < 2 * 257; i += NT) { const int h2 = i / 257, k = i % 257; bl[h2 * 260 + k] = relb[(2 * hp + h2) * 257 + k] * LOG2E; }
     float m_run = -1e30f, l_run = 0.f; f32x4 O[4];
 #pragma unroll
     for (int dt = 0; dt < 4; ++dt) O[dt] = (f32x4){0.f, 0.f, 0.f, 0.f};
     for (int c = c0; c <= 8; ++c) {
-        LAS bf16* Vt = Vt0 + (c & 1) * 128 * VTS;
-        scatter8(Vt, d0, key, v0); scatter8(Vt, d0 + 8, key, v1);
+        LAS bf16* Vt = Vt0 + (c & 1) * 128 * VTS; LAS bf16* Kl = Kl0 + (c & 1) * 64 * KLS;
+        *(LAS u32x4*)(Kl + kkey * KLS + kd0) = k0; *(LAS u32x4*)(Kl + kkey * KLS + kd0 + 8) = k1;
+        scatter8(Vt, 16 * wid, lane, v0); scatter8(Vt, 16 * wid + 8, lane, v1);
+        v0 = v0n; v1 = v1n; k0 = k0n; k1 = k1n;
+        if (c < 7) { vsrc += (size_t)64 * DINP; ksrc += (size_t)64 * DINP;
+            v0n = *(const u32x4*)vsrc; v1n = *(const u32x4*)(vsrc + 8); k0n = *(const u32x4*)ksrc; k1n = *(const u32x4*)(ksrc + 8); }
+        LDS_BARRIER();
         f32x4 st[4];
 #pragma unroll
         for (int kt = 0; kt < 4; ++kt) { st[kt] = (f32x4){0.f, 0.f, 0.f, 0.f};
 #pragma unroll
-            for (int ks = 0; ks < 2; ++ks) st[kt] = MFMA16(Kc[kt][ks], Qb[ks], st[kt]); }
-        if (c < 8) { vsrc += (size_t)64 * DINP; ksrc += (size_t)64 * DINP;
-            v0 = *(const u32x4*)vsrc; v1 = *(const u32x4*)(vsrc + 8);
-#pragma unroll
-            for (int kt = 0; kt < 4; ++kt)
-#pragma unroll
-                for (int ks = 0; ks < 2; ++ks) Kc[kt][ks] = *(const bf16x8*)(ksrc + (size_t)kt * 16 * DINP + ks * 32); }
-        LDS_BARRIER();
+            for (int ks = 0; ks < 2; ++ks) { const bf16x8 Ka = *(const LAS bf16x8*)(Kl + (kt * 16 + fr) * KLS + hl * 64 + ks * 32 + 8 * fq); st[kt] = MFMA16(Ka, Qb[ks], st[kt]); } }
         float mx = -1e30f;
         if (c >= 6) { const int relbase = (qg * 16 + fr) + 64 * (8 - c);
 #pragma unroll
             for (int kt = 0; kt < 4; ++kt)
 #pragma unroll
                 for (int r = 0; r < 4; ++r) { const int rel = relbase - (kt * 16 + 4 * fq + r); const int idx = (rel < 128 ? rel : 128) + 128;
-                    const float sv = st[kt][r] * 0.125f + bl[hl * 260 + idx]; st[kt][r] = sv; mx = fmaxf(mx, sv); }
+                    const float sv = st[kt][r] * (0.125f * LOG2E) + bl[hl * 260 + idx]; st[kt][r] = sv; mx = fmaxf(mx, sv); }
         } else { const float bc = bl[hl * 260 + 256];
 #pragma unroll
             for (int kt = 0; kt < 4; ++kt)
 #pragma unroll
-                for (int r = 0; r < 4; ++r) { const float sv = st[kt][r] * 0.125f + bc; st[kt][r] = sv; mx = fmaxf(mx, sv); } }
-        mx = fmaxf(mx, __shfl_xor(mx, 16)); mx = fmaxf(mx, __shfl_xor(mx, 32));
-        const float m_new = fmaxf(m_run, mx), alpha = fexp2((m_run - m_new) * LOG2E); float psum = 0.f;
-        const float mb = m_new * LOG2E;
+                for (int r = 0; r < 4; ++r) { const float sv = st[kt][r] * (0.125f * LOG2E) + bc; st[kt][r] = sv; mx = fmaxf(mx, sv); } }
+        if (__builtin_amdgcn_ballot_w64(mx > m_run + 8.f) != 0ull) {
+            mx = fmaxf(mx, __shfl_xor(mx, 16)); mx = fmaxf(mx, __shfl_xor(mx, 32));
+            const float m_new = fmaxf(m_run, mx), alpha = fexp2(m_run - m_new);
+            l_run *= alpha; m_run = m_new;
+#pragma unroll
+            for (int dt = 0; dt < 4; ++dt) O[dt] = O[dt] * alpha;
+        }
+        float psum = 0.f;
 #pragma unroll
         for (int kt = 0; kt < 4; ++kt)
 #pragma unroll
-            for (int r = 0; r < 4; ++r) { const float p = fexp2(st[kt][r] * LOG2E - mb); st[kt][r] = p; psum += p; }
-        psum += __shfl_xor(psum, 16); psum += __shfl_xor(psum, 32);
-        l_run = l_run * alpha + psum; m_run = m_new;
-#pragma unroll
-        for (int dt = 0; dt < 4; ++dt) O[dt] = O[dt] * alpha;
+            for (int r = 0; r < 4; ++r) { const float p = fexp2(st[kt][r] - m_run); st[kt][r] = p; psum += p; }
+        l_run += psum;
 #pragma unroll
         for (int kk = 0; kk < 2; ++kk) { const bf16x8 pb = pack_p(st[2 * kk], st[2 * kk + 1]);
 #pragma unroll
             for (int dt = 0; dt < 4; ++dt) { const bf16x8 Va = ld_tr_pair(Vt, hl * 64 + dt * 16 + fr, 32 * kk + 4 * fq, 32 * kk + 16 + 4 * fq); O[dt] = MFMA16(Va, pb, O[dt]); } }
     }
+    l_run += __shfl_xor(l_run, 16); l_run += __shfl_xor(l_run, 32);
     const float inv = 1.f / l_run;
 #pragma unroll
     for (int dt = 0; dt < 4; ++dt) { u32x2 w; w.x = pk2(O[dt][0] * inv, O[dt][1] * inv); w.y = pk2(O[dt][2] * inv, O[dt][3] * inv);
@@ -431,20 +440,19 @@
 }
 __device__ __forceinline__ bf16x8 pack8(const float (&o)[8]) { const u32x4 w = (u32x4){pk2(o[0], o[1]), pk2(o[2], o[3]), pk2(o[4], o[5]), pk2(o[6], o[7])}; return __builtin_bit_cast(bf16x8, w); }
 __device__ __forceinline__ void stage_vt(LAS bf16* Vt, const bf16* u, size_t tok0, int tid) {
-    for (int i = tid; i < 64 * 48; i += NT) { const int j = i / 48, cg8 = i % 48; const u32x4 v = *(const u32x4*)(u + (tok0 + j) * DINP + U_RV + cg8 * 8); scatter8(Vt, cg8 * 8, j, v); }
-}
-__device__ __forceinline__ void retkv_unit(LAS unsigned char* lds, const bf16* u, const float* ct, const float* st, float* kv, int b, int n, int tid, int wid, int lane) {
+    for (int i = tid; i < 64 * 48; i += NT) { const int j = i & 63, cg8 = i >> 6; const u32x4 v = *(const u32x4*)(u + (tok0 + j) * DINP + U_RV + cg8 * 8); scatter8(Vt, cg8 * 8, j, v); }
+}
+__device__ __forceinline__ void retkv_unit(LAS unsigned char* lds, const bf16* u, float* kv, int b, int n, int tid, int wid, int lane) {
     const int fr = lane & 15, fq = lane >> 4;
     LAS bf16* Vt = (LAS bf16*)lds; LAS bf16* Kt = Vt + 384 * VTS;
     const size_t tok0 = (size_t)b * SEQ + n * 64;
-    __syncthreads();
+    LDS_BARRIER();
     stage_vt(Vt, u, tok0, tid);
-    for (int i = tid; i < 64 * 24; i += NT) { const int j = i / 24, r = i % 24, h = r >> 2, dg = r & 3;
-        const bf16* src = u + (tok0 + j) * DINP + U_RK + h * 64 + dg * 8; const u32x4 a = *(const u32x4*)src, c = *(const u32x4*)(src + 32);
-        float o1[8], o2[8]; rope8(a, c, ct, st, n * 64 + j, dg, 0.125f * fexp2((float)(63 - j) * ret_logg2(h)), o1, o2);
-        const u32x4 w1 = (u32x4){pk2(o1[0], o1[1]), pk2(o1[2], o1[3]), pk2(o1[4], o1[5]), pk2(o1[6], o1[7])}, w2 = (u32x4){pk2(o2[0], o2[1]), pk2(o2[2], o2[3]), pk2(o2[4], o2[5]), pk2(o2[6], o2[7])};
-        scatter8(Kt, h * 64 + dg * 8, j, w1); scatter8(Kt, h * 64 + 32 + dg * 8, j, w2); }
-    __syncthreads();
+    for (int i = tid; i < 64 * 48; i += NT) { const int j = i & 63, cg8 = i >> 6, h = cg8 >> 3; const u32x4 a = *(const u32x4*)(u + (tok0 + j) * DINP + U_RK + cg8 * 8);
+        const float z = fexp2((float)(63 - j) * ret_logg2(h));
+        const u32x4 w = (u32x4){pk2(bflo(a.x) * z, bfhi(a.x) * z), pk2(bflo(a.y) * z, bfhi(a.y) * z), pk2(bflo(a.z) * z, bfhi(a.z) * z), pk2(bflo(a.w) * z, bfhi(a.w) * z)};
+        scatter8(Kt, cg8 * 8, j, w); }
+    LDS_BARRIER();
     for (int t = wid; t < 24; t += NWAVES) { const int h = t >> 2, et = t & 3;
         bf16x8 Va[2];
 #pragma unroll
@@ -458,25 +466,31 @@
             for (int r = 0; r < 4; ++r) dst[(et * 16 + 4 * fq + r) * 64 + dt * 16 + fr] = acc[r]; }
     }
 }
-__device__ __forceinline__ void scan_phase(const float* kv, bf16* state, int gtid, int gthreads) {
-    for (int g = gtid; g < BATCH * RH * 4096; g += gthreads) { const int ed = g & 4095, bh = g >> 12, h = bh % RH, b = bh / RH;
+__device__ __forceinline__ void scan_phase(const float* kv, bf16* state, int bx, int G, int tid) {
+    constexpr int TOT = BATCH * RH * 4096;
+    const int per_b = (TOT + G - 1) / G;
+    for (int e = tid; e < per_b; e += NT) { const int g = bx * per_b + e; if (g >= TOT) break;
+        const int ed = g & 4095, bh = g >> 12, h = bh % RH, b = bh / RH;
         const float gc = fexp2(64.f * ret_logg2(h)); float S = 0.f;
 #pragma unroll 8
         for (int n = 0; n < NC; ++n) { const size_t idx = (((size_t)b * NC + n) * RH + h) * 4096 + ed; const float v = kv[idx]; state[idx] = (bf16)(pk2(S, 0.f) & 0xffffu); S = S * gc + v; }
     }
 }
-__device__ __forceinline__ void retout_unit(LAS unsigned char* lds, const bf16* u, const float* ct, const float* st, const bf16* state, bf16* ymix, int b, int n, int tid, int wid, int lane) {
+__device__ __forceinline__ void retout_unit(LAS unsigned char* lds, const bf16* u, const bf16* state, bf16* ymix, int b, int n, int tid, int wid, int lane) {
     const int fr = lane & 15, fq = lane >> 4;
     LAS bf16* Vt = (LAS bf16*)lds;
     const size_t tok0 = (size_t)b * SEQ + n * 64;
-    __syncthreads();
+    LDS_BARRIER();
     stage_vt(Vt, u, tok0, tid);
-    __syncthreads();
+    LDS_BARRIER();
     for (int t = wid; t < 24; t += NWAVES) { const int h = t >> 2, ig = t & 3; const float lg2 = ret_logg2(h);
         const size_t tok_i = tok0 + ig * 16 + fr;
         bf16x8 Qb[2];
-        { const bf16* src = u + tok_i * DINP + U_RQ + h * 64 + fq * 8; const u32x4 a = *(const u32x4*)src, c = *(const u32x4*)(src + 32);
-          float o1[8], o2[8]; rope8(a, c, ct, st, n * 64 + ig * 16 + fr, fq, 1.f, o1, o2); Qb[0] = pack8(o1); Qb[1] = pack8(o2); }
+#pragma unroll
+        for (int ks = 0; ks < 2; ++ks) Qb[ks] = *(const bf16x8*)(u + tok_i * DINP + U_RQ + h * 64 + ks * 32 + 8 * fq);
+        u32x2 gw2[4];
+#pragma unroll
+        for (int et = 0; et < 4; ++et) gw2[et] = *(const u32x2*)(u + tok_i * DINP + U_RG + h * 64 + et * 16 + 4 * fq);
         f32x4 y[4];
         const bf16* sp = state + (((size_t)b * NC + n) * RH + h) * 4096;
         const float xi = fexp2((float)(ig * 16 + fr + 1) * lg2);
@@ -489,9 +503,8 @@
 #pragma unroll
         for (int jt = 0; jt < 4; ++jt) { sc[jt] = (f32x4){0.f, 0.f, 0.f, 0.f};
             if (jt <= ig) {
-                const bf16* src = u + (tok0 + jt * 16 + fr) * DINP + U_RK + h * 64 + fq * 8; const u32x4 a = *(const u32x4*)src, c = *(const u32x4*)(src + 32);
-                float o1[8], o2[8]; rope8(a, c, ct, st, n * 64 + jt * 16 + fr, fq, 0.125f, o1, o2);
-                sc[jt] = MFMA16(pack8(o1), Qb[0], sc[jt]); sc[jt] = MFMA16(pack8(o2), Qb[1], sc[jt]);
+#pragma unroll
+                for (int ks = 0; ks < 2; ++ks) { const bf16x8 Ka = *(const bf16x8*)(u + (tok0 + jt * 16 + fr) * DINP + U_RK + h * 64 + ks * 32 + 8 * fq); sc[jt] = MFMA16(Ka, Qb[ks], sc[jt]); }
 #pragma unroll
                 for (int r = 0; r < 4; ++r) { const int dlt = (ig * 16 + fr) - (jt * 16 + 4 * fq + r); sc[jt][r] = dlt >= 0 ? sc[jt][r] * fexp2((float)dlt * lg2) : 0.f; }
             } }
@@ -499,18 +512,18 @@
         for (int kk = 0; kk < 2; ++kk) { const bf16x8 pb = pack_p(sc[2 * kk], sc[2 * kk + 1]);
 #pragma unroll
             for (int et = 0; et < 4; ++et) { const bf16x8 Va = ld_tr_pair(Vt, h * 64 + et * 16 + fr, 32 * kk + 4 * fq, 32 * kk + 16 + 4 * fq); y[et] = MFMA16(Va, pb, y[et]); } }
-        float s = 0.f;
-#pragma unroll
-        for (int et = 0; et < 4; ++et) s += (y[et][0] + y[et][1]) + (y[et][2] + y[et][3]);
-        s += __shfl_xor(s, 16); s += __shfl_xor(s, 32);
-        const float mean = s * (1.f / 64.f); float q = 0.f;
+        float sm = 0.f;
+#pragma unroll
+        for (int et = 0; et < 4; ++et) sm += (y[et][0] + y[et][1]) + (y[et][2] + y[et][3]);
+        sm += __shfl_xor(sm, 16); sm += __shfl_xor(sm, 32);
+        const float mean = sm * (1.f / 64.f); float q = 0.f;
 #pragma unroll
         for (int et = 0; et < 4; ++et) { y[et] = y[et] - mean; q += (y[et][0] * y[et][0] + y[et][1] * y[et][1]) + (y[et][2] * y[et][2] + y[et][3] * y[et][3]); }
         q += __shfl_xor(q, 16); q += __shfl_xor(q, 32);
         const float rstd = rsqrtf(q * (1.f / 64.f) + EPS);
 #pragma unroll
-        for (int et = 0; et < 4; ++et) { const u32x2 gw2 = *(const u32x2*)(u + tok_i * DINP + U_RG + h * 64 + et * 16 + 4 * fq);
-            const float g0 = bflo(gw2.x), g1 = bfhi(gw2.x), g2 = bflo(gw2.y), g3 = bfhi(gw2.y);
+        for (int et = 0; et < 4; ++et) {
+            const float g0 = bflo(gw2[et].x), g1 = bfhi(gw2[et].x), g2 = bflo(gw2[et].y), g3 = bfhi(gw2[et].y);
             u32x2 o; o.x = pk2(g0 * sigmoidf_(g0) * y[et][0] * rstd, g1 * sigmoidf_(g1) * y[et][1] * rstd); o.y = pk2(g2 * sigmoidf_(g2) * y[et][2] * rstd, g3 * sigmoidf_(g3) * y[et][3] * rstd);
             *(u32x2*)(ymix + tok_i * DM + Y_RET + h * 64 + et * 16 + 4 * fq) = o; }
     }
@@ -603,42 +616,44 @@
         const int pb = 1 + 9 * l;
         if (IN(pb + 0)) {
 #ifndef NO_GEMM
-            const pg8::Gemm g{Hb, (const bf16*)(ws + WS_WIN) + (size_t)l * DINP * DM, M, DINP, DM}; const pg8::EpiOut E{Ub, DINP, 0};
+            const pg8::Gemm g{Hb, (const bf16*)(ws + WS_WIN) + (size_t)l * DINP * DM, M, DINP, DM}; const pg8::EpiOut E{Ub, DINP, 2, ct, st, U_RQ, U_RV, U_RK, SEQ};
             pg8::StaticOrder S; S.init(M, DINP, G, bx);
             REP(128) pg8::gemm_phase<pg8::EpiOut, pg8::StaticOrder, true, true>(lds, g, S, E);
 #endif
         }
         SEAM(pb + 0);
         if (IN(pb + 1)) {
+#ifndef NO_RETKV
+            for (int it = bx; it < 512; it += G) { REP(4) retkv_unit(lds, Ub, KV, it / NC, it % NC, tid, wid, lane); }
+#endif
+        }
+        SEAM(pb + 1);
+        if (IN(pb + 2)) {
+            REP(8) scan_phase(KV, STt, bx, G, tid);
             const float* relb = a.rel_bias + (size_t)l * AH * 257;
-            for (int it = bx; it < 1536 + 512 + 512; it += G) {
-                if (it < 1536) {
+            if ((G & 7) == 0) {
 #ifndef NO_ATTN
-                    const int hp = it % 3, bn = it / 3; REP(1) attn_unit(lds, Ub, relb, YM, bn / NC, bn % NC, hp, tid, wid, lane);
-#endif
-                } else if (it < 2048) {
+                const int per_x = G >> 3, xx = bx & 7, cc = bx >> 3;
+                for (int idx = cc; idx < 192; idx += per_x) { const int id = xx * 192 + idx; const int bh = id >> 7, n = id & 127;
+                    REP(1) attn_unit(lds, Ub, relb, YM, bh / 3, n, bh % 3, tid, wid, lane); }
+#endif
+            } else {
+                for (int it = bx; it < 1536; it += G) { const int hp = it % 3, bn = it / 3; attn_unit(lds, Ub, relb, YM, bn / NC, bn % NC, hp, tid, wid, lane); }
+            }
 #ifndef NO_CONV
-                    const int bn = it - 1536; REP(2) conv_unit(lds, Ub, a.conv_w + (size_t)l * CK * CW, a.conv_b + l * CW, a.conv_ln_g + l * CW, a.conv_ln_b + l * CW, YM, bn / NC, bn % NC, tid, wid, lane);
-#endif
-                } else {
-#ifndef NO_RETKV
-                    const int bn = it - 2048; REP(4) retkv_unit(lds, Ub, ct, st, KV, bn / NC, bn % NC, tid, wid, lane);
-#endif
-                }
-            }
-        }
-        SEAM(pb + 1);
-        if (IN(pb + 2)) REP(8) scan_phase(KV, STt, bx * NT + tid, G * NT);
+            for (int it = bx; it < 512; it += G) { REP(2) conv_unit(lds, Ub, a.conv_w + (size_t)l * CK * CW, a.conv_b + l * CW, a.conv_ln_g + l * CW, a.conv_ln_b + l * CW, YM, it / NC, it % NC, tid, wid, lane); }
+#endif
+        }
         SEAM(pb + 2);
         if (IN(pb + 3)) {
 #ifndef NO_RETOUT
-            REP(16) for (int it = bx; it < 512; it += G) retout_unit(lds, Ub, ct, st, STt, YM, it / NC, it % NC, tid, wid, lane);
+            REP(16) for (int it = bx; it < 512; it += G) retout_unit(lds, Ub, STt, YM, it / NC, it % NC, tid, wid, lane);
 #endif
         }
         SEAM(pb + 3);
         if (IN(pb + 4)) {
 #ifndef NO_GEMM
-            const pg8::Gemm g{YM, (const bf16*)(ws + WS_WOUT) + (size_t)l * DM * DM, M, DM, DM}; const pg8::EpiOut E{MIXb, DM, 0};
+            const pg8::Gemm g{YM, (const bf16*)(ws + WS_WOUT) + (size_t)l * DM * DM, M, DM, DM}; const pg8::EpiOut E{MIXb, DM, 0, nullptr, nullptr, 0, 0, 0, 1};
             pg8::StaticOrder S; S.init(M, DM, G, bx);
             REP(128) pg8::gemm_phase<pg8::EpiOut, pg8::StaticOrder, true, true>(lds, g, S, E);
 #endif
@@ -648,7 +663,7 @@
         SEAM(pb + 5);
         if (IN(pb + 6)) {
 #ifndef NO_GEMM
-            const pg8::Gemm g{Hb, (const bf16*)(ws + WS_WUP) + (size_t)l * DFF * DM, M, DFF, DM}; const pg8::EpiOut E{F1, DFF, 1};
+            const pg8::Gemm g{Hb, (const bf16*)(ws + WS_WUP) + (size_t)l * DFF * DM, M, DFF, DM}; const pg8::EpiOut E{F1, DFF, 1, nullptr, nullptr, 0, 0, 0, 1};
             pg8::StaticOrder S; S.init(M, DFF, G, bx);
             REP(128) pg8::gemm_phase<pg8::EpiOut, pg8::StaticOrder, true, true>(lds, g, S, E);
 #endif
@@ -656,7 +671,7 @@
         SEAM(pb + 6);
         if (IN(pb + 7)) {
 #ifndef NO_GEMM
-            const pg8::Gemm g{F1, (const bf16*)(ws + WS_WDN) + (size_t)l * DM * DFF, M, DM, DFF}; const pg8::EpiOut E{MIXb, DM, 0};
+            const pg8::Gemm g{F1, (const bf16*)(ws + WS_WDN) + (size_t)l * DM * DFF, M, DM, DFF}; const pg8::EpiOut E{MIXb, DM, 0, nullptr, nullptr, 0, 0, 0, 1};
             pg8::StaticOrder S; S.init(M, DM, G, bx);
             REP(128) pg8::gemm_phase<pg8::EpiOut, pg8::StaticOrder, true, true>(lds, g, S, E);
 #endif
```

Result: faster. 2.394 ms (-5.9%).
